# Kernel optimization log

Measured on AMD Instinct MI355X. Metric: run time of the kernel, lower is better.

The kernel has to match this reference:

```python
"""Hybrid decoder layer: macaron SwiGLU pair around a parallel-branch token-mixing block.

Per layer (pre-RMSNorm, plain residual adds):
  x = x + 1/2 * SwiGLU_1(RMSNorm(x))
  h = RMSNorm(x); z = h @ W_in + b_in   (single combined projection, columns partitioned among
      attention q/k/v, mLSTM q/k/v/output-gate/input-gate/forget-gate and the two branch gates)
  y_attn  = SlidingWindowGQA_with_sinks(q_a, k_a, v_a) @ W_proj_attn     (NoPE, window 128)
  y_mlstm = mLSTM_chunkwise(conv+silu(q_m, k_m), v_m, gates) @ W_proj_mlstm
  x = x + (sigmoid(g_attn) * y_attn + sigmoid(g_mlstm) * y_mlstm) @ W_out
  x = x + 1/2 * SwiGLU_2(RMSNorm(x))
final: RMSNorm(x).
Input x: (BATCH, SEQ, D_MODEL) float32. Output: (BATCH, SEQ, D_MODEL).
"""
import jax, jax.numpy as jnp
from jax import lax

D_MODEL = 1024
BATCH = 4
SEQ = 4096
DEPTH = 1

ATTN_HEAD_DIM = 64
ATTN_HEADS = D_MODEL // ATTN_HEAD_DIM
ATTN_KV_HEADS = ATTN_HEADS // 4
ATTN_GROUP = ATTN_HEADS // ATTN_KV_HEADS
WINDOW = 128

MLSTM_HEADS = 8
MLSTM_V_DIM = D_MODEL // MLSTM_HEADS
MLSTM_QK_DIM = MLSTM_V_DIM // 2
MLSTM_CHUNK = 64
CONV_WIDTH = 4
GATE_SOFTCAP = 15.0

D_FF = ((8 * D_MODEL // 3 + 127) // 128) * 128
FFN_RESIDUAL_WEIGHT = 0.5
NORM_EPS = 1e-6

SZ_AQ = ATTN_HEADS * ATTN_HEAD_DIM
SZ_AK = ATTN_KV_HEADS * ATTN_HEAD_DIM
SZ_AV = ATTN_KV_HEADS * ATTN_HEAD_DIM
SZ_MQ = MLSTM_HEADS * MLSTM_QK_DIM
SZ_MK = MLSTM_HEADS * MLSTM_QK_DIM
SZ_MV = MLSTM_HEADS * MLSTM_V_DIM
SZ_MO = MLSTM_HEADS * MLSTM_V_DIM
SZ_MI = MLSTM_HEADS
SZ_MF = MLSTM_HEADS
SZ_GATES = 2 * D_MODEL
SPLIT_POINTS = (
    SZ_AQ,
    SZ_AQ + SZ_AK,
    SZ_AQ + SZ_AK + SZ_AV,
    SZ_AQ + SZ_AK + SZ_AV + SZ_MQ,
    SZ_AQ + SZ_AK + SZ_AV + SZ_MQ + SZ_MK,
    SZ_AQ + SZ_AK + SZ_AV + SZ_MQ + SZ_MK + SZ_MV,
    SZ_AQ + SZ_AK + SZ_AV + SZ_MQ + SZ_MK + SZ_MV + SZ_MO,
    SZ_AQ + SZ_AK + SZ_AV + SZ_MQ + SZ_MK + SZ_MV + SZ_MO + SZ_MI,
    SZ_AQ + SZ_AK + SZ_AV + SZ_MQ + SZ_MK + SZ_MV + SZ_MO + SZ_MI + SZ_MF,
)
F_OFFSET = SPLIT_POINTS[7]
IN_WIDTH = SPLIT_POINTS[8] + SZ_GATES


def rms_norm(x, g):
    xf = x.astype(jnp.float32)
    y = xf * lax.rsqrt(jnp.mean(xf * xf, axis=-1, keepdims=True) + NORM_EPS)
    return (y * g.astype(jnp.float32)).astype(x.dtype)


def swiglu(x, w_gate, w_up, w_down):
    return (jax.nn.silu(x @ w_gate) * (x @ w_up)) @ w_down


def causal_depthwise_conv(x, w):
    s = x.shape[1]
    xp = jnp.pad(x, ((0, 0), (CONV_WIDTH - 1, 0), (0, 0)))
    out = xp[:, 0:s] * w[0]
    for j in range(1, CONV_WIDTH):
        out = out + xp[:, j:j + s] * w[j]
    return out


def sliding_window_attention(q, k, v, sinks):
    b, s = q.shape[0], q.shape[1]
    nb = s // WINDOW
    qb = q.reshape(b, nb, WINDOW, ATTN_KV_HEADS, ATTN_GROUP, ATTN_HEAD_DIM)

    def band(t):
        tp = jnp.pad(t, ((0, 0), (WINDOW, 0), (0, 0), (0, 0)))
        tp = tp.reshape(b, nb + 1, WINDOW, ATTN_KV_HEADS, ATTN_HEAD_DIM)
        return jnp.concatenate([tp[:, :-1], tp[:, 1:]], axis=2)

    kb, vb = band(k), band(v)
    scale = ATTN_HEAD_DIM ** -0.5
    scores = jnp.einsum('bnqhgd,bnkhd->bhgnqk', qb, kb).astype(jnp.float32) * scale
    qi = jnp.arange(WINDOW)[:, None]
    kj = jnp.arange(2 * WINDOW)[None, :]
    in_window = (kj > qi) & (kj <= qi + WINDOW)
    is_pad = (jnp.arange(nb)[:, None, None] == 0) & (kj < WINDOW)[None]
    valid = in_window[None] & ~is_pad
    scores = jnp.where(valid, scores, -jnp.inf)
    sink = jnp.broadcast_to(
        sinks.astype(jnp.float32).reshape(ATTN_KV_HEADS, ATTN_GROUP)[None, :, :, None, None, None],
        scores.shape[:-1] + (1,))
    probs = jax.nn.softmax(jnp.concatenate([scores, sink], axis=-1), axis=-1)[..., :-1]
    out = jnp.einsum('bhgnqk,bnkhd->bnqhgd', probs.astype(v.dtype), vb)
    return out.reshape(b, s, ATTN_HEADS * ATTN_HEAD_DIM)


def mlstm_chunkwise(q, k, v, i_pre, f_pre):
    b, s = q.shape[0], q.shape[1]
    nc = s // MLSTM_CHUNK
    f32 = jnp.float32

    def to_chunks(t):
        return t.astype(f32).reshape(b, nc, MLSTM_CHUNK, MLSTM_HEADS, t.shape[-1]).transpose(1, 0, 3, 2, 4)

    def gate_chunks(t):
        return t.astype(f32).reshape(b, nc, MLSTM_CHUNK, MLSTM_HEADS).transpose(1, 0, 3, 2)

    qc, kc, vc = to_chunks(q), to_chunks(k), to_chunks(v)
    ic = gate_chunks(i_pre)
    lfc = jax.nn.log_sigmoid(gate_chunks(f_pre))
    causal = jnp.tril(jnp.ones((MLSTM_CHUNK, MLSTM_CHUNK), dtype=bool))

    def step(carry, inp):
        c_prev, n_prev, m_prev = carry
        q_, k_, v_, i_, lf_ = inp
        cum = jnp.cumsum(lf_, axis=-1)
        logw = cum[..., :, None] - cum[..., None, :] + i_[..., None, :]
        logw = jnp.where(causal, logw, -jnp.inf)
        log_inter = cum + m_prev[..., None]
        m_t = jnp.maximum(log_inter, jnp.max(logw, axis=-1))
        w_intra = jnp.exp(logw - m_t[..., None])
        w_inter = jnp.exp(log_inter - m_t)
        sc = jnp.einsum('bhtd,bhsd->bhts', q_, k_) * w_intra
        num = jnp.einsum('bhts,bhsv->bhtv', sc, v_) + w_inter[..., None] * jnp.einsum('bhtd,bhdv->bhtv', q_, c_prev)
        den = jnp.sum(sc, axis=-1) + w_inter * jnp.einsum('bhtd,bhd->bht', q_, n_prev)
        h = num / jnp.maximum(jnp.abs(den), jnp.exp(-m_t))[..., None]
        total = cum[..., -1]
        log_k = total[..., None] - cum + i_
        m_new = jnp.maximum(total + m_prev, jnp.max(log_k, axis=-1))
        wk = jnp.exp(log_k - m_new[..., None])
        decay = jnp.exp(total + m_prev - m_new)
        c_new = decay[..., None, None] * c_prev + jnp.einsum('bhs,bhsd,bhsv->bhdv', wk, k_, v_)
        n_new = decay[..., None] * n_prev + jnp.einsum('bhs,bhsd->bhd', wk, k_)
        return (c_new, n_new, m_new), h

    init = (jnp.zeros((b, MLSTM_HEADS, MLSTM_QK_DIM, MLSTM_V_DIM), f32),
            jnp.zeros((b, MLSTM_HEADS, MLSTM_QK_DIM), f32),
            jnp.zeros((b, MLSTM_HEADS), f32))
    _, hs = lax.scan(step, init, (qc, kc, vc, ic, lfc))
    return hs.transpose(1, 0, 3, 2, 4).reshape(b, s, MLSTM_HEADS, MLSTM_V_DIM)


def softcap(t):
    return GATE_SOFTCAP * jnp.tanh(t / GATE_SOFTCAP)


def setup_inputs(seed: int = 0) -> dict:
    key = jax.random.key(seed)
    ks = jax.random.split(key, 24)
    f32 = jnp.float32

    def dense(k, fan_in, fan_out):
        return jax.random.normal(k, (DEPTH, fan_in, fan_out), f32) * fan_in ** -0.5

    def gain(k, shape):
        return 1.0 + 0.05 * jax.random.normal(k, shape, f32)

    b_in = 0.02 * jax.random.normal(ks[7], (DEPTH, IN_WIDTH), f32)
    f_bias = jnp.linspace(3.0, 6.0, MLSTM_HEADS, dtype=f32)
    b_in = b_in.at[:, F_OFFSET:F_OFFSET + SZ_MF].add(f_bias)
    return {
        "x": jax.random.normal(ks[0], (BATCH, SEQ, D_MODEL), f32),
        "ffn1_norm": gain(ks[1], (DEPTH, D_MODEL)),
        "ffn1_w_gate": dense(ks[2], D_MODEL, D_FF),
        "ffn1_w_up": dense(ks[3], D_MODEL, D_FF),
        "ffn1_w_down": dense(ks[4], D_FF, D_MODEL),
        "mix_norm": gain(ks[5], (DEPTH, D_MODEL)),
        "w_in": dense(ks[6], D_MODEL, IN_WIDTH),
        "b_in": b_in,
        "attn_sinks": 0.5 * jax.random.normal(ks[8], (DEPTH, ATTN_HEADS), f32),
        "mlstm_conv": jax.random.normal(ks[9], (DEPTH, CONV_WIDTH, SZ_MQ + SZ_MK), f32) * CONV_WIDTH ** -0.5,
        "mlstm_head_norm": gain(ks[10], (DEPTH, MLSTM_HEADS, MLSTM_V_DIM)),
        "w_proj_attn": dense(ks[11], SZ_AQ, D_MODEL),
        "w_proj_mlstm": dense(ks[12], SZ_MV, D_MODEL),
        "w_out": dense(ks[13], D_MODEL, D_MODEL),
        "ffn2_norm": gain(ks[14], (DEPTH, D_MODEL)),
        "ffn2_w_gate": dense(ks[15], D_MODEL, D_FF),
        "ffn2_w_up": dense(ks[16], D_MODEL, D_FF),
        "ffn2_w_down": dense(ks[17], D_FF, D_MODEL),
        "final_norm": gain(ks[18], (D_MODEL,)),
    }


def reference(x, ffn1_norm, ffn1_w_gate, ffn1_w_up, ffn1_w_down, mix_norm, w_in, b_in,
              attn_sinks, mlstm_conv, mlstm_head_norm, w_proj_attn, w_proj_mlstm, w_out,
              ffn2_norm, ffn2_w_gate, ffn2_w_up, ffn2_w_down, final_norm):
    b, s, _ = x.shape
    for l in range(DEPTH):
        h = rms_norm(x, ffn1_norm[l])
        x = x + FFN_RESIDUAL_WEIGHT * swiglu(h, ffn1_w_gate[l], ffn1_w_up[l], ffn1_w_down[l])

        h = rms_norm(x, mix_norm[l])
        z = h @ w_in[l] + b_in[l]
        a_q, a_k, a_v, m_q, m_k, m_v, m_o, m_i, m_f, g_pre = jnp.split(z, SPLIT_POINTS, axis=-1)

        y_attn = sliding_window_attention(
            a_q.reshape(b, s, ATTN_HEADS, ATTN_HEAD_DIM),
            a_k.reshape(b, s, ATTN_KV_HEADS, ATTN_HEAD_DIM),
            a_v.reshape(b, s, ATTN_KV_HEADS, ATTN_HEAD_DIM),
            attn_sinks[l]) @ w_proj_attn[l]

        qk = jax.nn.silu(causal_depthwise_conv(jnp.concatenate([m_q, m_k], axis=-1), mlstm_conv[l]))
        mq = qk[..., :SZ_MQ].reshape(b, s, MLSTM_HEADS, MLSTM_QK_DIM)
        mk = qk[..., SZ_MQ:].reshape(b, s, MLSTM_HEADS, MLSTM_QK_DIM) * MLSTM_QK_DIM ** -0.5
        mv = m_v.reshape(b, s, MLSTM_HEADS, MLSTM_V_DIM)
        hm = mlstm_chunkwise(mq, mk, mv,
                             softcap(m_i.astype(jnp.float32)), softcap(m_f.astype(jnp.float32)))
        hm = rms_norm(hm, mlstm_head_norm[l]).reshape(b, s, SZ_MV)
        hm = (jax.nn.sigmoid(m_o.astype(jnp.float32)) * hm).astype(x.dtype)
        y_mlstm = hm @ w_proj_mlstm[l]

        gates = jax.nn.sigmoid(g_pre.astype(jnp.float32)).astype(x.dtype).reshape(b, s, 2, D_MODEL)
        merged = gates[:, :, 0] * y_attn + gates[:, :, 1] * y_mlstm
        x = x + merged @ w_out[l]

        h = rms_norm(x, ffn2_norm[l])
        x = x + FFN_RESIDUAL_WEIGHT * swiglu(h, ffn2_w_gate[l], ffn2_w_up[l], ffn2_w_down[l])
    return rms_norm(x, final_norm)
```

## Files before the change

kernel.hip:

```cpp
#include <hip/hip_runtime.h>
#include <cstdio>
#include <cstdint>
namespace pg8 {
#define PG8_LAS __attribute__((address_space(3)))
typedef unsigned short bf16_t;
typedef short bf16x8 __attribute__((ext_vector_type(8)));
typedef float f32x4 __attribute__((ext_vector_type(4)));
typedef unsigned u32x4 __attribute__((ext_vector_type(4)));
typedef unsigned u32x2 __attribute__((ext_vector_type(2)));
constexpr int BM = 256, BK = 64, HALF = 128, HTB = HALF * BK * 2  , STAGE_BYTES = 8 * HTB, NXCD = 8, WGM = 8;
constexpr float RMS_EPS = 1e-6f;

__host__ __device__ __forceinline__ int lds_byte(int r, int c) { const int st = (r >> 4) * 2 + (c >> 5), rr = r & 15, cc = c & 31, ob = rr * 64 + cc * 2; return st * 1024 + (ob ^ (((ob >> 9) & 1) << 5)); }
__host__ __device__ __forceinline__ void stage_rc(int b, int& R, int& C) { const int st = b / 1024, sb = b % 1024, swz = sb ^ (((sb >> 9) & 1) << 5); R = (st >> 1) * 16 + swz / 64; C = (st & 1) * 32 + (swz % 64) / 2; }
__host__ __device__ __forceinline__ int perm32(int rho) { const int n = rho >> 4, i = rho & 15; return 8 * (i >> 2) + 4 * n + (i & 3); }

struct Unit { int pm, pn; };
struct Gemm { const bf16_t* A; const bf16_t* A2; const bf16_t* Bt; int lda, ldb, K, ksplit; };

struct StaticOrder {
    int nM, nN, nwg, G, c;
    __host__ __device__ void init(int M, int N, int G_, int c_) { nM = M / BM; nN = N / BM; nwg = nM * nN; G = G_; c = c_; }
    __host__ __device__ bool next(int i, Unit& u) const {
        const long L = (long)i * G + c; if (L >= nwg) return false;
        int wgid = (int)L; { const int q = nwg / NXCD, r = nwg % NXCD, xcd = wgid % NXCD, off = wgid / NXCD; wgid = (xcd < r ? xcd * (q + 1) : r * (q + 1) + (xcd - r) * q) + off; }
        const int nig = WGM * nN, gid = wgid / nig, fm = gid * WGM, gsz = (nM - fm) < WGM ? (nM - fm) : WGM;
        u.pm = fm + ((wgid % nig) % gsz); u.pn = (wgid % nig) / gsz; return true;
    }
    __device__ __forceinline__ void a_ready(const Unit&) const {}
    __device__ __forceinline__ void done(const Unit&) const {}
};

typedef float f32x2_t __attribute__((ext_vector_type(2))); typedef __bf16 bf16x2_t __attribute__((ext_vector_type(2)));
__device__ __forceinline__ unsigned cvt_pk_bf16(float lo, float hi) { f32x2_t v = {lo, hi}; bf16x2_t b = __builtin_convertvector(v, bf16x2_t); return __builtin_bit_cast(unsigned, b); }
__device__ __forceinline__ float fast_sigmoid(float x) { return __builtin_amdgcn_rcpf(1.0f + __builtin_amdgcn_exp2f(-1.4426950408889634f * x)); }
__device__ __forceinline__ float rstd_of(float ssq) { return __builtin_amdgcn_rsqf(ssq * (1.0f / 1024.0f) + RMS_EPS); }

struct EpiSwiglu {
    static constexpr bool PERM = true, HAS_MID = false;
    bf16_t* O; int ldo; const float* ssq;
    __device__ __forceinline__ void operator()(const f32x4 (&acc)[2][2][4][2], const Unit& u, int wr, int wc, int fr, int fq) const {
        const int row0 = u.pm * BM + wr * 64 + fr, col0 = u.pn * HALF + wc * 32 + 8 * fq;
#pragma unroll
        for (int ai = 0; ai < 2; ++ai)
#pragma unroll
            for (int m = 0; m < 4; ++m) {
                const int r = row0 + ai * HALF + m * 16; const float rs = rstd_of(ssq[r]);
                float o[8];
#pragma unroll
                for (int n = 0; n < 2; ++n)
#pragma unroll
                    for (int j = 0; j < 4; ++j) { const float gv = acc[ai][0][m][n][j] * rs, uv = acc[ai][1][m][n][j] * rs; o[4 * n + j] = gv * fast_sigmoid(gv) * uv; }
                u32x4 w; w.x = cvt_pk_bf16(o[0], o[1]); w.y = cvt_pk_bf16(o[2], o[3]); w.z = cvt_pk_bf16(o[4], o[5]); w.w = cvt_pk_bf16(o[6], o[7]);
                *(u32x4*)(O + (size_t)r * ldo + col0) = w;
            }
    }
};
struct EpiRes {
    static constexpr bool PERM = false, HAS_MID = false;
    const float* R; float* X; bf16_t* Xb; float* ssq; float alpha;
    __device__ __forceinline__ void operator()(const f32x4 (&acc)[2][2][4][2], const Unit& u, int wr, int wc, int fr, int fq) const {
        const int row0 = u.pm * BM + wr * 64 + fr, col0 = u.pn * BM + wc * 32 + 4 * fq;
#pragma unroll
        for (int ai = 0; ai < 2; ++ai)
#pragma unroll
            for (int m = 0; m < 4; ++m) {
                const int r = row0 + ai * HALF + m * 16; float sq = 0.f;
#pragma unroll
                for (int bj = 0; bj < 2; ++bj)
#pragma unroll
                    for (int n = 0; n < 2; ++n) {
                        const size_t off = (size_t)r * 1024 + col0 + bj * HALF + n * 16;
                        const f32x4 x = *(const f32x4*)(R + off) + acc[ai][bj][m][n] * alpha;
                        *(f32x4*)(X + off) = x; sq += (x[0] * x[0] + x[1] * x[1]) + (x[2] * x[2] + x[3] * x[3]);
                        if (Xb) { u32x2 w; w.x = cvt_pk_bf16(x[0], x[1]); w.y = cvt_pk_bf16(x[2], x[3]); *(u32x2*)(Xb + off) = w; }
                    }
                sq += __shfl_xor(sq, 16); sq += __shfl_xor(sq, 32);
                if (fq == 0) atomicAdd(ssq + r, sq);
            }
    }
};
struct EpiWin {
    static constexpr bool PERM = true, HAS_MID = false;
    bf16_t* Z; int ldz; float* IF; const float* bias; const float* ssq;
    __device__ __forceinline__ void operator()(const f32x4 (&acc)[2][2][4][2], const Unit& u, int wr, int wc, int fr, int fq) const {
        const int row0 = u.pm * BM + wr * 64 + fr, cw = wc * 32 + 8 * fq;
        const bool ztile = u.pn < 18;
#pragma unroll
        for (int ai = 0; ai < 2; ++ai)
#pragma unroll
            for (int m = 0; m < 4; ++m) {
                const int r = row0 + ai * HALF + m * 16; const float rs = rstd_of(ssq[r]);
#pragma unroll
                for (int bj = 0; bj < 2; ++bj) {
                    const int c = u.pn * BM + bj * HALF + cw;
                    const f32x4 v0 = acc[ai][bj][m][0] * rs + *(const f32x4*)(bias + c), v1 = acc[ai][bj][m][1] * rs + *(const f32x4*)(bias + c + 4);
                    if (ztile) { u32x4 w; w.x = cvt_pk_bf16(v0[0], v0[1]); w.y = cvt_pk_bf16(v0[2], v0[3]); w.z = cvt_pk_bf16(v1[0], v1[1]); w.w = cvt_pk_bf16(v1[2], v1[3]);
                        *(u32x4*)(Z + (size_t)r * ldz + c) = w; }
                    else if (bj == 0 && cw < 16) { *(f32x4*)(IF + (size_t)r * 16 + cw) = v0; *(f32x4*)(IF + (size_t)r * 16 + cw + 4) = v1; }
                }
            }
    }
};
struct EpiGate {
    static constexpr bool PERM = true, HAS_MID = false;
    bf16_t* Z; int ldz, off0, off1; const float* bias; const float* ssq;
    __device__ __forceinline__ void operator()(const f32x4 (&acc)[2][2][4][2], const Unit& u, int wr, int wc, int fr, int fq) const {
        const int row0 = u.pm * BM + wr * 64 + fr, cw = wc * 32 + 8 * fq;
        const int cdst0 = (u.pn < 4 ? off0 : off1) + (u.pn & 3) * BM;
#pragma unroll
        for (int ai = 0; ai < 2; ++ai)
#pragma unroll
            for (int m = 0; m < 4; ++m) {
                const int r = row0 + ai * HALF + m * 16; const float rs = rstd_of(ssq[r]);
#pragma unroll
                for (int bj = 0; bj < 2; ++bj) {
                    const int c = u.pn * BM + bj * HALF + cw;
                    const f32x4 v0 = acc[ai][bj][m][0] * rs + *(const f32x4*)(bias + c), v1 = acc[ai][bj][m][1] * rs + *(const f32x4*)(bias + c + 4);
                    u32x4 w; w.x = cvt_pk_bf16(fast_sigmoid(v0[0]), fast_sigmoid(v0[1])); w.y = cvt_pk_bf16(fast_sigmoid(v0[2]), fast_sigmoid(v0[3]));
                    w.z = cvt_pk_bf16(fast_sigmoid(v1[0]), fast_sigmoid(v1[1])); w.w = cvt_pk_bf16(fast_sigmoid(v1[2]), fast_sigmoid(v1[3]));
                    *(u32x4*)(Z + (size_t)r * ldz + cdst0 + bj * HALF + cw) = w;
                }
            }
    }
};
struct EpiProj {
    static constexpr bool PERM = true, HAS_MID = true;
    const bf16_t* Z; int ldz, off0, off1; bf16_t* O;
    __device__ __forceinline__ static float bfl(unsigned w) { return __builtin_bit_cast(float, w << 16); }
    __device__ __forceinline__ static float bfh(unsigned w) { return __builtin_bit_cast(float, w & 0xffff0000u); }
    __device__ __forceinline__ void mid(f32x4 (&acc)[2][2][4][2], const Unit& u, int wr, int wc, int fr, int fq) const {
        unsigned base = (unsigned)((u.pm * BM + wr * 64 + fr) * ldz + u.pn * BM + wc * 32 + 8 * fq) * 2u; asm volatile("" : "+v"(base));
        const char* zb = (const char*)Z;
#pragma unroll
        for (int ai = 0; ai < 2; ++ai)
#pragma unroll
            for (int m = 0; m < 4; ++m) {
#pragma unroll
                for (int bj = 0; bj < 2; ++bj) {
                    const unsigned o = base + (unsigned)(((ai * HALF + m * 16) * ldz + bj * HALF) * 2);
                    const u32x4 a = *(const u32x4*)(zb + o + (unsigned)(off0 * 2)), b = *(const u32x4*)(zb + o + (unsigned)(off1 * 2));
#pragma unroll
                    for (int q = 0; q < 4; ++q) {
                        const float rl = bfl(a[q]) * __builtin_amdgcn_rcpf(fmaxf(bfl(b[q]), 1e-30f)), rh = bfh(a[q]) * __builtin_amdgcn_rcpf(fmaxf(bfh(b[q]), 1e-30f));
                        acc[ai][bj][m][q >> 1][(q & 1) * 2] *= rl; acc[ai][bj][m][q >> 1][(q & 1) * 2 + 1] *= rh;
                    }
                    asm volatile("" ::: "memory");
                }
            }
    }
    __device__ __forceinline__ void operator()(const f32x4 (&acc)[2][2][4][2], const Unit& u, int wr, int wc, int fr, int fq) const {
        const int row0 = u.pm * BM + wr * 64 + fr, cw = wc * 32 + 8 * fq;
#pragma unroll
        for (int ai = 0; ai < 2; ++ai)
#pragma unroll
            for (int m = 0; m < 4; ++m) {
                const int r = row0 + ai * HALF + m * 16;
#pragma unroll
                for (int bj = 0; bj < 2; ++bj) {
                    const int c = u.pn * BM + bj * HALF + cw;
                    const u32x4 b = *(const u32x4*)(Z + (size_t)r * ldz + off1 + c);
                    u32x4 w;
#pragma unroll
                    for (int q = 0; q < 4; ++q) w[q] = cvt_pk_bf16(acc[ai][bj][m][q >> 1][(q & 1) * 2] * fmaxf(bfl(b[q]), 1e-30f), acc[ai][bj][m][q >> 1][(q & 1) * 2 + 1] * fmaxf(bfh(b[q]), 1e-30f));
                    *(u32x4*)(O + (size_t)r * 1024 + c) = w;
                    asm volatile("" ::: "memory");
                }
            }
    }
};
template <class Epi, class Sched, bool ALIGN_EPI = false, bool SP2 = false>
__device__ __forceinline__ void gemm_phase(PG8_LAS unsigned char* lds, const Gemm g, const Sched& S, const Epi& E) {
    const int tid = threadIdx.x, wid = __builtin_amdgcn_readfirstlane(tid >> 6), lane = tid & 63, wr = wid >> 2, wc = wid & 3, fr = lane & 15, fq = lane >> 4;
    const int K = g.K, nt = K / BK;
    unsigned voffA[2], voffB[2];
#pragma unroll
    for (int i = 0; i < 2; ++i) { int R, C; stage_rc(tid * 16 + i * 8192, R, C); const int Rb = Epi::PERM ? ((R & ~31) + perm32(R & 31)) : R;
        voffA[i] = (unsigned)(R * g.lda + C) * 2u; voffB[i] = (unsigned)(Rb * g.ldb + C) * 2u; }
    const size_t kstep = (size_t)(BK * 2);
    const size_t hstepA = (size_t)HALF * g.lda * 2, hstepB = (size_t)HALF * g.ldb * 2;
    const size_t tstepA = 2 * hstepA, tstepB = 2 * hstepB;
    const unsigned ldsw = (unsigned)wid * 1024u;
    const int aoff = lds_byte(wr * 64 + fr, fq * 8), boff = lds_byte(wc * 32 + fr, fq * 8);
#define PG8_SA(b, h) (((b) * 2 + (h)) * HTB)
#define PG8_SB(b, h) ((4 + (b) * 2 + (h)) * HTB)
#define PG8_STAGE(bufoff, gbase, voff) do { _Pragma("unroll") for (int _i = 0; _i < 2; ++_i) \
        __builtin_amdgcn_global_load_lds((const unsigned*)((const char*)(gbase) + (voff)[_i]), (PG8_LAS unsigned*)(lds + (bufoff) + ldsw + _i * 8192), 16, 0, 0); } while (0)
#define PG8_LDA(dst, b, h) do { _Pragma("unroll") for (int m = 0; m < 4; ++m) _Pragma("unroll") for (int k = 0; k < 2; ++k) dst[m][k] = *(const PG8_LAS bf16x8*)(lds + PG8_SA(b, h) + aoff + m * 2048 + k * 1024); } while (0)
#define PG8_LDB(dst, b, h) do { _Pragma("unroll") for (int n = 0; n < 2; ++n) _Pragma("unroll") for (int k = 0; k < 2; ++k) dst[n][k] = *(const PG8_LAS bf16x8*)(lds + PG8_SB(b, h) + boff + n * 2048 + k * 1024); } while (0)
#define PG8_MMA(ai, bj, At, Bt) do { __builtin_amdgcn_s_setprio(1); _Pragma("unroll") for (int m = 0; m < 4; ++m) _Pragma("unroll") for (int n = 0; n < 2; ++n) _Pragma("unroll") for (int k = 0; k < 2; ++k) \
        acc[ai][bj][m][n] = __builtin_amdgcn_mfma_f32_16x16x32_bf16(Bt[n][k], At[m][k], acc[ai][bj][m][n], 0, 0, 0); __builtin_amdgcn_s_setprio(0); } while (0)
#define PG8_WAIT_V(n) asm volatile("s_waitcnt vmcnt(" #n ")" ::: "memory")
#define PG8_WAIT_L(n) asm volatile("s_waitcnt lgkmcnt(" #n ")" ::: "memory")
#define PG8_BAR __builtin_amdgcn_s_barrier()
#define PG8_SCHED __builtin_amdgcn_sched_barrier(0)
    Unit cur, nxt; int ui = 0;
    if (!S.next(0, cur)) return;
    f32x4 acc[2][2][4][2];
#pragma unroll
    for (int a = 0; a < 2; ++a)
#pragma unroll
        for (int b = 0; b < 2; ++b)
#pragma unroll
            for (int m = 0; m < 4; ++m)
#pragma unroll
                for (int n = 0; n < 2; ++n) acc[a][b][m][n] = (f32x4){0.f, 0.f, 0.f, 0.f};
    bf16x8 At[4][2], B0[2][2], B1[2][2];
    const char* cA = (const char*)g.A + (size_t)cur.pm * tstepA; const char* cA2 = (const char*)g.A2 + (size_t)cur.pm * tstepA; const char* cB = (const char*)g.Bt + (size_t)cur.pn * tstepB;
    S.a_ready(cur);
    if constexpr (SP2) {
        PG8_STAGE(PG8_SB(0, 0), cB, voffB); PG8_STAGE(PG8_SB(0, 1), cB + hstepB, voffB); PG8_STAGE(PG8_SA(0, 0), cA, voffA); PG8_STAGE(PG8_SA(0, 1), cA + hstepA, voffA);
        if (wr == 1) PG8_BAR;
        PG8_WAIT_V(2); PG8_BAR;
        PG8_STAGE(PG8_SB(1, 0), cB + kstep, voffB); PG8_STAGE(PG8_SA(1, 0), cA + kstep, voffA); PG8_STAGE(PG8_SB(1, 1), cB + hstepB + kstep, voffB);
        PG8_WAIT_V(6); PG8_BAR;
    } else {
        PG8_STAGE(PG8_SB(0, 0), cB, voffB); PG8_STAGE(PG8_SA(0, 0), cA, voffA); PG8_STAGE(PG8_SB(0, 1), cB + hstepB, voffB); PG8_STAGE(PG8_SA(0, 1), cA + hstepA, voffA);
        if (wr == 1) PG8_BAR;
        PG8_WAIT_V(4); PG8_BAR;
        PG8_STAGE(PG8_SB(1, 0), cB + kstep, voffB); PG8_STAGE(PG8_SA(1, 0), cA + kstep, voffA); PG8_STAGE(PG8_SB(1, 1), cB + hstepB + kstep, voffB);
        PG8_WAIT_V(6); PG8_BAR;
    }
    for (;;) {
        const bool has_next = S.next(ui + 1, nxt);
        const char* nA = has_next ? (const char*)g.A + (size_t)nxt.pm * tstepA : cA; const char* nA2 = has_next ? (const char*)g.A2 + (size_t)nxt.pm * tstepA : cA2; const char* nB = has_next ? (const char*)g.Bt + (size_t)nxt.pn * tstepB : cB;
        for (int t = 0; t < nt; t += 2) {
            const bool last = (t == nt - 2);
            if constexpr (Epi::HAS_MID) { if (t == g.ksplit) E.mid(acc, cur, wr, wc, fr, fq); }
            const char* a1 = ((t + 1) < g.ksplit ? cA : cA2) + (size_t)(t + 1) * kstep;
            const char* a2 = last ? nA : ((t + 2) < g.ksplit ? cA : cA2) + (size_t)(t + 2) * kstep; const char* b2 = last ? nB : cB + (size_t)(t + 2) * kstep;
            const char* a3 = a2 + kstep; const char* b3 = b2 + kstep;
            if (last && has_next) S.a_ready(nxt);
            if constexpr (SP2) {
            PG8_LDB(B0, 0, 0); PG8_LDB(B1, 0, 1); PG8_SCHED; PG8_LDA(At, 0, 0); PG8_STAGE(PG8_SA(1, 1), a1 + hstepA, voffA);
            PG8_WAIT_V(8); PG8_WAIT_L(0); PG8_BAR; PG8_MMA(0, 0, At, B0); PG8_MMA(0, 1, At, B1); PG8_BAR; PG8_SCHED;
            PG8_LDA(At, 0, 1); PG8_STAGE(PG8_SB(0, 0), b2, voffB); PG8_STAGE(PG8_SB(0, 1), b2 + hstepB, voffB); PG8_STAGE(PG8_SA(0, 0), a2, voffA);
            PG8_WAIT_V(8); PG8_WAIT_L(0); PG8_BAR; PG8_MMA(1, 0, At, B0); PG8_MMA(1, 1, At, B1); PG8_BAR; PG8_SCHED;
            PG8_LDB(B0, 1, 0); PG8_LDB(B1, 1, 1); PG8_SCHED; PG8_LDA(At, 1, 0); PG8_STAGE(PG8_SA(0, 1), a2 + hstepA, voffA);
            PG8_WAIT_V(8); PG8_WAIT_L(0); PG8_BAR; PG8_MMA(0, 0, At, B0); PG8_MMA(0, 1, At, B1); PG8_BAR; PG8_SCHED;
            PG8_LDA(At, 1, 1); PG8_STAGE(PG8_SB(1, 0), b3, voffB); PG8_STAGE(PG8_SB(1, 1), b3 + hstepB, voffB); PG8_STAGE(PG8_SA(1, 0), a3, voffA);
            PG8_WAIT_V(8); PG8_WAIT_L(0); PG8_BAR; PG8_MMA(1, 0, At, B0); PG8_MMA(1, 1, At, B1); PG8_BAR; PG8_SCHED;
            } else {
            PG8_LDB(B0, 0, 0); PG8_SCHED; PG8_LDA(At, 0, 0); PG8_STAGE(PG8_SA(1, 1), a1 + hstepA, voffA);
            PG8_WAIT_L(8); PG8_BAR; PG8_WAIT_L(0); PG8_MMA(0, 0, At, B0); PG8_BAR; PG8_SCHED;
            PG8_LDB(B1, 0, 1); PG8_STAGE(PG8_SB(0, 0), b2, voffB);
            PG8_BAR; PG8_WAIT_L(0); PG8_MMA(0, 1, At, B1); PG8_BAR;
            PG8_LDA(At, 0, 1); PG8_STAGE(PG8_SA(0, 0), a2, voffA);
            PG8_BAR; PG8_WAIT_L(0); PG8_MMA(1, 0, At, B0); PG8_BAR; PG8_SCHED;
            PG8_STAGE(PG8_SB(0, 1), b2 + hstepB, voffB);
            PG8_WAIT_V(6); PG8_BAR; PG8_MMA(1, 1, At, B1); PG8_BAR;
            PG8_LDB(B0, 1, 0); PG8_SCHED; PG8_LDA(At, 1, 0); PG8_STAGE(PG8_SA(0, 1), a2 + hstepA, voffA);
            PG8_WAIT_L(8); PG8_BAR; PG8_WAIT_L(0); PG8_MMA(0, 0, At, B0); PG8_BAR; PG8_SCHED;
            PG8_LDB(B1, 1, 1); PG8_STAGE(PG8_SB(1, 0), b3, voffB);
            PG8_BAR; PG8_WAIT_L(0); PG8_MMA(0, 1, At, B1); PG8_BAR;
            PG8_LDA(At, 1, 1); PG8_STAGE(PG8_SA(1, 0), a3, voffA);
            PG8_BAR; PG8_WAIT_L(0); PG8_MMA(1, 0, At, B0); PG8_BAR; PG8_SCHED;
            PG8_STAGE(PG8_SB(1, 1), b3 + hstepB, voffB);
            PG8_WAIT_V(6); PG8_BAR; PG8_MMA(1, 1, At, B1); PG8_BAR;
            }
        }
        if constexpr (ALIGN_EPI) { if (wr == 0) PG8_BAR; }
        E(acc, cur, wr, wc, fr, fq); S.done(cur);
        if (!has_next) break;
#pragma unroll
        for (int a = 0; a < 2; ++a)
#pragma unroll
            for (int b = 0; b < 2; ++b)
#pragma unroll
                for (int m = 0; m < 4; ++m)
#pragma unroll
                    for (int n = 0; n < 2; ++n) acc[a][b][m][n] = (f32x4){0.f, 0.f, 0.f, 0.f};
        cur = nxt; cA = nA; cA2 = nA2; cB = nB; ++ui;
        if constexpr (ALIGN_EPI) { if (wr == 1) PG8_BAR; }
    }
    PG8_WAIT_V(0);
    if constexpr (!ALIGN_EPI) { if (wr == 0) PG8_BAR; }
    PG8_BAR;

#undef PG8_SA
#undef PG8_SB
#undef PG8_STAGE
#undef PG8_LDA
#undef PG8_LDB
#undef PG8_MMA
#undef PG8_WAIT_V
#undef PG8_WAIT_L
#undef PG8_BAR
#undef PG8_SCHED
}
}

constexpr int NWAVES = 8;
constexpr int BATCH = 4, SEQ = 4096, DM = 1024, M = BATCH * SEQ, FF = 2816, INW = 6672;
constexpr int NGU = 2 * FF;
constexpr int ZP = 4608;
constexpr int NWIN = 4864;
constexpr int NZREAL = 4624;
constexpr size_t MiB = 1u << 20;
constexpr size_t WS_CTL = 0, CTL_ZERO_BYTES = 1 * MiB;
constexpr size_t WS_BIN = 1 * MiB, WS_BG = WS_BIN + 32768;
constexpr size_t WS_WG = 2 * MiB, WS_WPROJ = 6 * MiB, WS_WOUT = 10 * MiB, WS_WGU2 = 12 * MiB, WS_WD2 = 23 * MiB;
constexpr size_t WS_ST = 29 * MiB;
constexpr size_t WS_WGU1 = 29 * MiB, WS_WD1 = 40 * MiB, WS_WIN = WS_WD1 + 5767168;
constexpr size_t WS_XB = 61 * MiB;
constexpr size_t WS_BIG = 93 * MiB;
constexpr size_t WS_IF = 237 * MiB;
constexpr size_t WS_END = 240 * MiB;
static_assert(WS_WIN + (size_t)NWIN * 1024 * 2 <= WS_XB && WS_ST + 32 * MiB <= WS_XB && WS_WD2 + (size_t)1024 * FF * 2 <= WS_ST, "ws map");
constexpr int CW_BAR = 4096;
constexpr size_t CTL_SSQ = 512 * 1024;
constexpr int RING_OFF = 0, RING_BYTES = 131072;
constexpr int LDSCTL_OFF = 151552, MISC_OFF = LDSCTL_OFF + 320;
constexpr int LDS_BYTES = 155648;

#define GAS __attribute__((address_space(1)))
#define LAS __attribute__((address_space(3)))
typedef unsigned short bf16;
typedef unsigned v4u __attribute__((ext_vector_type(4)));
typedef unsigned v2u __attribute__((ext_vector_type(2)));
typedef float f32x4 __attribute__((ext_vector_type(4)));
typedef short bf16x8 __attribute__((ext_vector_type(8)));
typedef GAS unsigned gu32;
#define RLX_AGENT __ATOMIC_RELAXED, __HIP_MEMORY_SCOPE_AGENT
#define LDS_WAIT() asm volatile("s_waitcnt lgkmcnt(0)" ::: "memory")
#define VM_WAIT() asm volatile("s_waitcnt vmcnt(0)" ::: "memory")
__device__ __forceinline__ unsigned f2bf(float f) { unsigned u = __builtin_bit_cast(unsigned, f); return (u + 0x7fffu + ((u >> 16) & 1u)) >> 16; }
__device__ __forceinline__ unsigned pk2(float lo, float hi) { return f2bf(lo) | (f2bf(hi) << 16); }
__device__ __forceinline__ float bf2f(unsigned short b) { return __builtin_bit_cast(float, (unsigned)b << 16); }

#define XB_TMO      128
#define XB_XCNT(j)  (256  + 64 * (j))
#define XB_XSUB(j)  (1280 + 64 * (j))
#define XB_XGEN(j)  (2304 + 64 * (j))
#define XB_TOP      3328
#define XB_TOPGEN   3392
#define XCD_BAR_WORDS 3456
#define XB_SPIN_CAP (1u << 23)
__device__ __forceinline__ unsigned xb_ld(unsigned* p)              { return __hip_atomic_load(p, __ATOMIC_RELAXED, __HIP_MEMORY_SCOPE_AGENT); }
__device__ __forceinline__ unsigned xb_add(unsigned* p, unsigned v) { return __hip_atomic_fetch_add(p, v, __ATOMIC_RELAXED, __HIP_MEMORY_SCOPE_AGENT); }
__device__ __forceinline__ unsigned xb_xcc_id() { return (unsigned)__builtin_amdgcn_s_getreg((3 << 11) | 20) & 0xFu; }
#define XB_SPIN(cond, bar) do { unsigned _sp = 0; while (cond) { __builtin_amdgcn_s_sleep(1); \
    if ((++_sp & 255u) == 0u) { if (xb_ld(&(bar)[XB_TMO])) break; if (_sp > XB_SPIN_CAP) { atomicAdd(&(bar)[XB_TMO], 1u); break; } } } } while (0)
struct XcdBarrier { unsigned* bar; unsigned x; volatile LAS unsigned* st; };
__device__ __forceinline__ XcdBarrier xcd_barrier_post(unsigned* bar, volatile LAS unsigned* st) {
    XcdBarrier b; b.bar = bar; b.x = xb_xcc_id(); b.st = st;
    if (threadIdx.x == 0) (void)xb_add(&bar[XB_XCNT(b.x)], 1u);
    return b;
}
__device__ __forceinline__ void xcd_barrier_complete(unsigned* bar, unsigned x, unsigned& nloc, unsigned& nx) {
    const unsigned G = gridDim.x * gridDim.y * gridDim.z;
    unsigned sum, cnt, mine, sp = 0u;
    for (;;) {
        sum = 0u; cnt = 0u; mine = 0u;
#pragma unroll
        for (unsigned j = 0; j < 16; ++j) { const unsigned c = xb_ld(&bar[XB_XCNT(j)]); sum += c; cnt += (c > 0u) ? 1u : 0u; mine = (j == x) ? c : mine; }
        if (sum == G) break;
        __builtin_amdgcn_s_sleep(1);
        if ((++sp & 255u) == 0u) { if (xb_ld(&bar[XB_TMO])) break; if (sp > XB_SPIN_CAP) { atomicAdd(&bar[XB_TMO], 1u); break; } }
    }
    nloc = mine > 0u ? mine : 1u; nx = cnt > 0u ? cnt : 1u;
}
__device__ __forceinline__ void xcd_barrier(const XcdBarrier& b) {
    asm volatile("s_waitcnt vmcnt(0)" ::: "memory");
    __syncthreads();
    if (threadIdx.x == 0) {
        unsigned* bar = b.bar;
        __builtin_amdgcn_s_waitcnt(0);
        unsigned nloc = b.st[0], nx = b.st[1];
        if (nloc == 0u) { xcd_barrier_complete(bar, b.x, nloc, nx); b.st[0] = nloc; b.st[1] = nx; }
        const unsigned old = xb_add(&bar[XB_XSUB(b.x)], 1u);
        const unsigned gen = old / nloc;
        if (old + 1u == (gen + 1u) * nloc) {
            __builtin_amdgcn_fence(__ATOMIC_RELEASE, "agent");
            asm volatile("s_waitcnt vmcnt(0)" ::: "memory");
            const unsigned og = xb_add(&bar[XB_TOP], 1u);
            const unsigned tg = og / nx;
            if (og + 1u == (tg + 1u) * nx) xb_add(&bar[XB_TOPGEN], 1u);
            else XB_SPIN(xb_ld(&bar[XB_TOPGEN]) == tg, bar);
            __builtin_amdgcn_fence(__ATOMIC_ACQUIRE, "agent");
            xb_add(&bar[XB_XGEN(b.x)], 1u);
            asm volatile("s_waitcnt vmcnt(0)" ::: "memory");
        } else {
            XB_SPIN(xb_ld(&bar[XB_XGEN(b.x)]) == gen, bar);
            __builtin_amdgcn_fence(__ATOMIC_ACQUIRE, "agent");
            asm volatile("s_waitcnt vmcnt(0)" ::: "memory");
        }
    }
    __syncthreads();
}

__device__ __forceinline__ float wave_sum(float v) {
#pragma unroll
    for (int o = 1; o < 64; o <<= 1) v += __shfl_xor(v, o);
    return v;
}
template <class RowMap>
__device__ __forceinline__ void transpose_item(const float* W, int N, const float* g, LAS float* scr, int item, int lane, const RowMap& rm) {
    const int nblk = (N + 31) / 32, kb = item / nblk, nb = item % nblk, k0 = 64 * kb, n0 = 32 * nb;
    const int nl = lane & 31, nsrc = n0 + nl;
#pragma unroll 8
    for (int i = 0; i < 32; ++i) { const int kk = 2 * i + (lane >> 5); float v = nsrc < N ? W[(size_t)(k0 + kk) * N + nsrc] : 0.f; if (g) v *= g[k0 + kk]; scr[kk * 33 + nl] = v; }
    LDS_WAIT(); asm volatile("" ::: "memory");
    const int c = lane & 7;
#pragma unroll
    for (int j = 0; j < 4; ++j) { const int n = (lane >> 3) + 8 * j; const LAS float* s = scr + (8 * c) * 33 + n;
        v4u o; o.x = pk2(s[0 * 33], s[1 * 33]); o.y = pk2(s[2 * 33], s[3 * 33]); o.z = pk2(s[4 * 33], s[5 * 33]); o.w = pk2(s[6 * 33], s[7 * 33]);
        if (n0 + n < N) *(GAS v4u*)(rm(n0 + n) + k0 + 8 * c) = o; }
    LDS_WAIT(); asm volatile("" ::: "memory");
}
struct RmGate { bf16* W; __device__ __forceinline__ bf16* operator()(int n) const { return W + (size_t)(256 * (n >> 7) + (n & 127)) * 1024; } };
struct RmUp   { bf16* W; __device__ __forceinline__ bf16* operator()(int n) const { return W + (size_t)(256 * (n >> 7) + 128 + (n & 127)) * 1024; } };
struct RmLin  { bf16* W; int ld, koff; __device__ __forceinline__ bf16* operator()(int n) const { return W + (size_t)n * ld + koff; } };
struct RmWin  { bf16* Win; bf16* Wg; __device__ __forceinline__ bf16* operator()(int n) const { return n < NZREAL ? Win + (size_t)n * 1024 : Wg + (size_t)(n - NZREAL) * 1024; } };


namespace nv {
constexpr int S = 4096, AH = 16, AKV = 4, HD = 64, WIN_ = 128, MH = 8, CH = 64;
constexpr float EPS = 1e-6f, CAP = 15.0f;
__device__ __forceinline__ float sigmoidf_(float x) { return 1.0f / (1.0f + expf(-x)); }
__device__ __forceinline__ float siluf_(float x) { return x / (1.0f + expf(-x)); }
__device__ __forceinline__ float ld(const bf16* p) { return bf2f(*p); }
__device__ __forceinline__ void st(bf16* p, float v) { *p = (bf16)f2bf(v); }
__device__ __forceinline__ void attn_item(bf16* Z, const float* sinks, int w, int lane) {
    const int r = w / AH, hq = w % AH, hk = hq / (AH / AKV), t = r % S, rb = r - t;
    const float q = ld(Z + (size_t)r * ZP + hq * HD + lane);
    float m = sinks[hq], l = 1.0f, acc = 0.f;
    const int j0 = t - (WIN_ - 1) < 0 ? 0 : t - (WIN_ - 1);
    for (int j = j0; j <= t; ++j) {
        const float kv = ld(Z + (size_t)(rb + j) * ZP + 1024 + hk * HD + lane);
        const float s = wave_sum(q * kv) * 0.125f;
        const float mn = fmaxf(m, s), f = expf(m - mn), p = expf(s - mn);
        l = l * f + p; acc = acc * f + p * ld(Z + (size_t)(rb + j) * ZP + 1280 + hk * HD + lane); m = mn;
    }
    st(Z + (size_t)r * ZP + hq * HD + lane, acc / l);
}
__device__ __forceinline__ void conv_item(const bf16* Z, const float* cw, bf16* qk, int idx) {
    const int r = idx >> 10, c = idx & 1023, t = r % S;
    float a = 0.f;
#pragma unroll
    for (int j = 0; j < 4; ++j) { const int tt = t - 3 + j; if (tt >= 0) a += ld(Z + (size_t)(r - 3 + j) * ZP + 1536 + c) * cw[j * 1024 + c]; }
    a = siluf_(a); if (c >= 512) a *= 0.125f;
    st(qk + (size_t)r * 1024 + c, a);
}
constexpr int MLSTM_LDS = (64 * 128 * 3 + 64 * 65 * 3 + 64 * 6 + 8 + 64) * 4;
__device__ __forceinline__ void mlstm_seq(bf16* Z, const float* IF, const bf16* qk, const float* hnorm, int bh, LAS float* sm) {
    LAS float* Cs = sm; LAS float* qs = Cs + 64 * 128; LAS float* ks = qs + 64 * 65; LAS float* vs = ks + 64 * 65; LAS float* Ss = vs + 64 * 128; LAS float* ns = Ss + 64 * 65;
    LAS float* ig = ns + 64; LAS float* cum = ig + 64; LAS float* mt = cum + 64; LAS float* wint = mt + 64; LAS float* wk = wint + 64; LAS float* hs = wk + 64; LAS float* sc = hs + 64 * 128; LAS float* den = sc + 8;
    const int h = bh % MH, b = bh / MH, tid = threadIdx.x;
    for (int i = tid; i < 64 * 128; i += 512) Cs[i] = 0.f;
    if (tid < 64) ns[tid] = 0.f;
    if (tid == 0) sc[0] = 0.f;
    __syncthreads();
    for (int c = 0; c < S / CH; ++c) {
        const size_t r0 = (size_t)b * S + c * CH;
        for (int i = tid; i < 64 * 64; i += 512) { const int t = i >> 6, d = i & 63; qs[t * 65 + d] = ld(qk + (r0 + t) * 1024 + h * 64 + d); ks[t * 65 + d] = ld(qk + (r0 + t) * 1024 + 512 + h * 64 + d); }
        for (int i = tid; i < 64 * 128; i += 512) { const int t = i >> 7, v = i & 127; vs[i] = ld(Z + (r0 + t) * ZP + 2560 + h * 128 + v); }
        if (tid < 64) {
            const float ip = IF[(r0 + tid) * 16 + h], fp = IF[(r0 + tid) * 16 + 8 + h];
            ig[tid] = CAP * tanhf(ip / CAP);
            const float fc = CAP * tanhf(fp / CAP);
            cum[tid] = fc >= 0.f ? -log1pf(expf(-fc)) : fc - log1pf(expf(fc));
        }
        __syncthreads();
        if (tid == 0) { float a = 0.f; for (int t = 0; t < 64; ++t) { a += cum[t]; cum[t] = a; } }
        __syncthreads();
        const float m_prev = sc[0];
        if (tid < 64) {
            float mx = -INFINITY;
            for (int s = 0; s <= tid; ++s) mx = fmaxf(mx, cum[tid] - cum[s] + ig[s]);
            const float li = cum[tid] + m_prev, m = fmaxf(li, mx);
            mt[tid] = m; wint[tid] = expf(li - m);
        }
        if (tid == 64) {
            const float total = cum[63]; float mx = -INFINITY;
            for (int s = 0; s < 64; ++s) mx = fmaxf(mx, total - cum[s] + ig[s]);
            const float mn = fmaxf(total + m_prev, mx);
            sc[1] = mn; sc[2] = expf(total + m_prev - mn);
        }
        __syncthreads();
        if (tid < 64) wk[tid] = expf(cum[63] - cum[tid] + ig[tid] - sc[1]);
        for (int i = tid; i < 64 * 64; i += 512) {
            const int t = i >> 6, s = i & 63; float v = 0.f;
            if (s <= t) { float d = 0.f; for (int k = 0; k < 64; ++k) d = fmaf(qs[t * 65 + k], ks[s * 65 + k], d); v = d * expf(cum[t] - cum[s] + ig[s] - mt[t]); }
            Ss[t * 65 + s] = v;
        }
        __syncthreads();
        if (tid < 64) { float d = 0.f; for (int s = 0; s < 64; ++s) d += Ss[tid * 65 + s]; float qn = 0.f; for (int k = 0; k < 64; ++k) qn = fmaf(qs[tid * 65 + k], ns[k], qn);
            d += wint[tid] * qn; den[tid] = fmaxf(fabsf(d), expf(-mt[tid])); }
        __syncthreads();
        for (int i = tid; i < 64 * 128; i += 512) {
            const int t = i >> 7, v = i & 127; float a = 0.f, bq = 0.f;
            for (int s = 0; s <= t; ++s) a = fmaf(Ss[t * 65 + s], vs[s * 128 + v], a);
            for (int k = 0; k < 64; ++k) bq = fmaf(qs[t * 65 + k], Cs[k * 128 + v], bq);
            hs[i] = (a + wint[t] * bq) / den[t];
        }
        __syncthreads();
        for (int i = tid; i < 64 * 128; i += 512) {
            const int d = i >> 7, v = i & 127; float a = 0.f;
            for (int s = 0; s < 64; ++s) a = fmaf(wk[s] * ks[s * 65 + d], vs[s * 128 + v], a);
            Cs[i] = sc[2] * Cs[i] + a;
        }
        if (tid < 64) { float a = 0.f; for (int s = 0; s < 64; ++s) a = fmaf(wk[s], ks[s * 65 + tid], a); ns[tid] = sc[2] * ns[tid] + a; }
        {
            const int wv = tid >> 6, lane = tid & 63;
            for (int t = wv; t < 64; t += 8) {
                const float a = hs[t * 128 + lane], bb = hs[t * 128 + 64 + lane];
                const float rr = rsqrtf(wave_sum(a * a + bb * bb) * (1.0f / 128.0f) + EPS);
                bf16* zr = Z + (r0 + t) * ZP;
                st(zr + 2560 + h * 128 + lane, sigmoidf_(ld(zr + 3584 + h * 128 + lane)) * a * rr * hnorm[h * 128 + lane]);
                st(zr + 2560 + h * 128 + 64 + lane, sigmoidf_(ld(zr + 3584 + h * 128 + 64 + lane)) * bb * rr * hnorm[h * 128 + 64 + lane]);
            }
        }
        __syncthreads();
        if (tid == 0) sc[0] = sc[1];
        __syncthreads();
    }
}
}

namespace att {
typedef float f32x16 __attribute__((ext_vector_type(16)));
typedef short s16x4 __attribute__((ext_vector_type(4)));
constexpr int KSTR = 144, VSTR = 192, STG_STR = 144;
constexpr int LDS_K = 0, LDS_V = 256 * KSTR, LDS_STG = LDS_V + 256 * VSTR, LDS_END = LDS_STG + 8 * 32 * STG_STR;
__device__ __forceinline__ s16x4 tr_read(LAS const unsigned char* p) { return __builtin_bit_cast(s16x4, __builtin_amdgcn_ds_read_tr16_b64_v4i16((LAS s16x4*)p)); }
__device__ __forceinline__ unsigned pk_bf16(float lo, float hi) { return pg8::cvt_pk_bf16(lo, hi); }

__device__ __forceinline__ void attn_unit(bf16* Z, const float* sinks, int b, int hkv, int qb, LAS unsigned char* lds) {
    const int tid = threadIdx.x, lane = tid & 63, wave = __builtin_amdgcn_readfirstlane(tid >> 6), c = lane & 31, hi = lane >> 5;
    const int q0 = qb * 128; const size_t rowbase = (size_t)b * SEQ;
#pragma unroll
    for (int i = 0; i < 4; ++i) {
        const int idx = tid + 512 * i, kk = idx >> 3, ch = idx & 7, pos = q0 - 128 + kk;
        v4u kv = (v4u){0u, 0u, 0u, 0u}, vv = (v4u){0u, 0u, 0u, 0u};
        if (pos >= 0) { const bf16* zr = Z + (rowbase + pos) * ZP + hkv * 64 + ch * 8; kv = *(const v4u*)(zr + 1024); vv = *(const v4u*)(zr + 1280); }
        *(LAS v4u*)(lds + LDS_K + kk * KSTR + ch * 16) = kv;
        *(LAS v4u*)(lds + LDS_V + kk * VSTR + ch * 16) = vv;
    }
    __syncthreads();
    const int hq = hkv * 4 + (wave >> 1);
    const float sink8 = sinks[hq] * 8.0f;
    const float cs = 0.125f * 1.4426950408889634f;
#pragma unroll 1
    for (int blk = 0; blk < 2; ++blk) {
        const int i32 = 2 * (wave & 1) + blk, qs = q0 + 32 * i32;
        bf16* qrow = Z + (rowbase + qs + c) * ZP + hq * 64;
        bf16x8 qf[4];
#pragma unroll
        for (int s = 0; s < 4; ++s) qf[s] = *(const bf16x8*)(qrow + 16 * s + 8 * hi);
        f32x16 st[5];
#pragma unroll
        for (int j = 0; j < 5; ++j) {
            LAS const unsigned char* kb = lds + LDS_K + (32 * i32 + 32 * j + c) * KSTR + hi * 16;
            f32x16 acc = {};
#pragma unroll
            for (int s = 0; s < 4; ++s) { const bf16x8 kf = *(LAS const bf16x8*)(kb + s * 32); acc = __builtin_amdgcn_mfma_f32_32x32x16_bf16(kf, qf[s], acc, 0, 0, 0); }
            st[j] = acc;
        }
#pragma unroll
        for (int r = 0; r < 16; ++r) {
            const int rr = (r & 3) + 8 * (r >> 2) + 4 * hi;
            if (!(rr > c)) st[0][r] = -INFINITY;
            if (!(rr <= c)) st[4][r] = -INFINITY;
        }
        if (qb == 0) {
#pragma unroll
            for (int j = 0; j < 5; ++j)
#pragma unroll
                for (int r = 0; r < 16; ++r) { const int rr = (r & 3) + 8 * (r >> 2) + 4 * hi; if (32 * i32 + 32 * j + rr < 128) st[j][r] = -INFINITY; }
        }
        float m = sink8;
#pragma unroll
        for (int j = 0; j < 5; ++j)
#pragma unroll
            for (int r = 0; r < 16; ++r) m = fmaxf(m, st[j][r]);
        m = fmaxf(m, __shfl_xor(m, 32));
        const float mb = m * cs; float sum = 0.f;
        bf16x8 pf[5][2];
#pragma unroll
        for (int j = 0; j < 5; ++j) {
            float p[16];
#pragma unroll
            for (int r = 0; r < 16; ++r) { p[r] = __builtin_amdgcn_exp2f(st[j][r] * cs - mb); sum += p[r]; }
#pragma unroll
            for (int s = 0; s < 2; ++s) { v4u w; w.x = pk_bf16(p[8 * s], p[8 * s + 1]); w.y = pk_bf16(p[8 * s + 2], p[8 * s + 3]); w.z = pk_bf16(p[8 * s + 4], p[8 * s + 5]); w.w = pk_bf16(p[8 * s + 6], p[8 * s + 7]);
                pf[j][s] = __builtin_bit_cast(bf16x8, w); }
        }
        sum += __shfl_xor(sum, 32);
        sum += __builtin_amdgcn_exp2f(sink8 * cs - mb);
        f32x16 ot[2] = {};
        const int g16 = (lane >> 4) & 1, q4 = (lane & 15) >> 2, p4 = lane & 3;
        LAS const unsigned char* vb = lds + LDS_V + (32 * i32 + 4 * hi + q4) * VSTR + (16 * g16 + 4 * p4) * 2;
#pragma unroll
        for (int j = 0; j < 5; ++j)
#pragma unroll
            for (int s = 0; s < 2; ++s)
#pragma unroll
                for (int db = 0; db < 2; ++db) {
                    const s16x4 lo = tr_read(vb + (32 * j + 16 * s) * VSTR + db * 64), hh = tr_read(vb + (32 * j + 16 * s + 8) * VSTR + db * 64);
                    const bf16x8 vf = (bf16x8){lo[0], lo[1], lo[2], lo[3], hh[0], hh[1], hh[2], hh[3]};
                    ot[db] = __builtin_amdgcn_mfma_f32_32x32x16_bf16(vf, pf[j][s], ot[db], 0, 0, 0);
                }
        const float inv = __builtin_amdgcn_rcpf(sum);
        LAS unsigned char* stg = lds + LDS_STG + wave * (32 * STG_STR);
#pragma unroll
        for (int db = 0; db < 2; ++db)
#pragma unroll
            for (int g = 0; g < 4; ++g) {
                v2u w; w.x = pk_bf16(ot[db][4 * g] * inv, ot[db][4 * g + 1] * inv); w.y = pk_bf16(ot[db][4 * g + 2] * inv, ot[db][4 * g + 3] * inv);
                *(LAS v2u*)(stg + c * STG_STR + (32 * db + 8 * g + 4 * hi) * 2) = w;
            }
        LDS_WAIT(); asm volatile("" ::: "memory");
#pragma unroll
        for (int it = 0; it < 4; ++it) {
            const int row = it * 8 + (lane >> 3), chn = lane & 7;
            const v4u v = *(LAS const v4u*)(stg + row * STG_STR + chn * 16);
            *(v4u*)(Z + (rowbase + qs + row) * ZP + hq * 64 + chn * 8) = v;
        }
        LDS_WAIT(); asm volatile("" ::: "memory");
    }
    __syncthreads();
}
}

namespace ml {
using att::f32x16; using att::s16x4; using att::tr_read; using att::pk_bf16;
constexpr int QSTR = 144, KWSTR = 192, VSTR = 320, CSTR = 144, HSTR = 528;
constexpr float LOG2E = 1.4426950408889634f;
__device__ __forceinline__ float logsig(float x) { return x >= 0.f ? -log1pf(expf(-x)) : x - log1pf(expf(x)); }
__device__ __forceinline__ float fexp(float x) { return __builtin_amdgcn_exp2f(x * LOG2E); }
__device__ __forceinline__ float bflo(unsigned w) { return __builtin_bit_cast(float, w << 16); }
__device__ __forceinline__ float bfhi(unsigned w) { return __builtin_bit_cast(float, w & 0xffff0000u); }
__device__ __forceinline__ void gates(const float* IF, size_t r0, int h, int lane, float& cum, float& g, float& pm) {
    const float zi = IF[(r0 + lane) * 16 + h], zf = IF[(r0 + lane) * 16 + 8 + h];
    const float ig = 15.0f * tanhf(zi * (1.0f / 15.0f)), fc = 15.0f * tanhf(zf * (1.0f / 15.0f));
    float cs = logsig(fc);
#pragma unroll
    for (int o = 1; o < 64; o <<= 1) { const float t = __shfl_up(cs, o); if (lane >= o) cs += t; }
    cum = cs; g = ig - cs; float p = g;
#pragma unroll
    for (int o = 1; o < 64; o <<= 1) { const float t = __shfl_up(p, o); if (lane >= o) p = fmaxf(p, t); }
    pm = p;
}
__device__ __forceinline__ void conv8(const bf16* Z, size_t row, int tpos, int col, const float* cw, int cwc, float (&o)[8]) {
    float a[8];
#pragma unroll
    for (int e = 0; e < 8; ++e) a[e] = 0.f;
#pragma unroll
    for (int j = 0; j < 4; ++j) {
        if (tpos - 3 + j >= 0) {
            const v4u x = *(const v4u*)(Z + (row - 3 + j) * ZP + col);
            const f32x4 w0 = *(const f32x4*)(cw + j * 1024 + cwc), w1 = *(const f32x4*)(cw + j * 1024 + cwc + 4);
            a[0] += bflo(x.x) * w0[0]; a[1] += bfhi(x.x) * w0[1]; a[2] += bflo(x.y) * w0[2]; a[3] += bfhi(x.y) * w0[3];
            a[4] += bflo(x.z) * w1[0]; a[5] += bfhi(x.z) * w1[1]; a[6] += bflo(x.w) * w1[2]; a[7] += bfhi(x.w) * w1[3];
        }
    }
#pragma unroll
    for (int e = 0; e < 8; ++e) o[e] = a[e] * pg8::fast_sigmoid(a[e]);
}
__device__ __forceinline__ v4u pack8(const float (&o)[8]) { v4u w; w.x = pk_bf16(o[0], o[1]); w.y = pk_bf16(o[2], o[3]); w.z = pk_bf16(o[4], o[5]); w.w = pk_bf16(o[6], o[7]); return w; }

constexpr int A_KW = 0, A_V = 64 * KWSTR, A_END = A_V + 64 * VSTR;
__device__ __forceinline__ void phaseA_unit(const bf16* Z, const float* IF, const float* cw, bf16* CT, float* NL, float* SCAL, int u, LAS unsigned char* lds) {
    const int tid = threadIdx.x, lane = tid & 63, wave = __builtin_amdgcn_readfirstlane(tid >> 6), c = lane & 31, hi = lane >> 5;
    const int h = (u >> 6) & 7, b = u >> 9, cc = u & 63; const size_t r0 = (size_t)b * SEQ + cc * 64;
    float cum, g, pm; gates(IF, r0, h, lane, cum, g, pm);
    const float P = __shfl(pm, 63), total = __shfl(cum, 63);
    const float wkv = fexp(g - P);
    if (tid == 0) { SCAL[u * 4] = total; SCAL[u * 4 + 1] = P; }
    {
        const int t = tid >> 3, ch8 = tid & 7; const float wk_t = __shfl(wkv, wave * 8 + (lane >> 3)) * 0.125f;
        float kf[8]; conv8(Z, r0 + t, cc * 64 + t, 2048 + h * 64 + ch8 * 8, cw, 512 + h * 64 + ch8 * 8, kf);
#pragma unroll
        for (int e = 0; e < 8; ++e) kf[e] *= wk_t;
        *(LAS v4u*)(lds + A_KW + t * KWSTR + ch8 * 16) = pack8(kf);
    }
#pragma unroll
    for (int i = 0; i < 2; ++i) { const int idx = tid + 512 * i, tt = idx >> 4, chv = idx & 15;
        *(LAS v4u*)(lds + A_V + tt * VSTR + chv * 16) = *(const v4u*)(Z + (r0 + tt) * ZP + 2560 + h * 128 + chv * 8); }
    __syncthreads();
    const int db = wave >> 2, vb = wave & 3, g16 = (lane >> 4) & 1, q4 = (lane & 15) >> 2, p4 = lane & 3;
    f32x16 acc = {};
    LAS const unsigned char* ka = lds + A_KW + (8 * hi + q4) * KWSTR + (32 * db + 16 * g16 + 4 * p4) * 2;
    LAS const unsigned char* va = lds + A_V + (8 * hi + q4) * VSTR + (32 * vb + 16 * g16 + 4 * p4) * 2;
#pragma unroll
    for (int ks = 0; ks < 4; ++ks) {
        const s16x4 a0 = tr_read(ka + (16 * ks) * KWSTR), a1 = tr_read(ka + (16 * ks + 4) * KWSTR);
        const s16x4 b0 = tr_read(va + (16 * ks) * VSTR), b1 = tr_read(va + (16 * ks + 4) * VSTR);
        acc = __builtin_amdgcn_mfma_f32_32x32x16_bf16((bf16x8){a0[0], a0[1], a0[2], a0[3], a1[0], a1[1], a1[2], a1[3]}, (bf16x8){b0[0], b0[1], b0[2], b0[3], b1[0], b1[1], b1[2], b1[3]}, acc, 0, 0, 0);
    }
    bf16* crow = CT + ((size_t)u * 128 + 32 * vb + c) * 64 + 32 * db + 4 * hi;
#pragma unroll
    for (int gq = 0; gq < 4; ++gq) { v2u w; w.x = pk_bf16(acc[4 * gq], acc[4 * gq + 1]); w.y = pk_bf16(acc[4 * gq + 2], acc[4 * gq + 3]); *(v2u*)(crow + 8 * gq) = w; }
    if (tid < 64) { float s = 0.f;
#pragma unroll 8
        for (int sidx = 0; sidx < 64; ++sidx) s += bf2f(*(LAS const unsigned short*)(lds + A_KW + sidx * KWSTR + tid * 2));
        NL[u * 64 + tid] = s; }
    __syncthreads();
}

__device__ __forceinline__ void scan_phase(bf16* CT, float* NL, float* SCAL, int bx, int G, int tid) {
    for (int gid = bx * 512 + tid; gid < 32 * 4096; gid += G * 512) {
        const int bh = gid >> 12, e2 = gid & 4095, u0 = bh * 64;
        unsigned* p = (unsigned*)CT + (size_t)u0 * 4096 + e2;
        float s0 = 0.f, s1 = 0.f, sn = 0.f, m = 0.f;
#pragma unroll 8
        for (int cidx = 0; cidx < 64; ++cidx) {
            const unsigned w = p[(size_t)cidx * 4096];
            const float tot = SCAL[(u0 + cidx) * 4], P = SCAL[(u0 + cidx) * 4 + 1];
            const float Mx = fmaxf(m, P), dec = fexp(m - Mx), ee = fexp(P - Mx);
            p[(size_t)cidx * 4096] = pk_bf16(s0, s1);
            s0 = dec * s0 + ee * bflo(w); s1 = dec * s1 + ee * bfhi(w);
            if (e2 < 64) { float* np = NL + (u0 + cidx) * 64 + e2; const float nl = *np; *np = sn; sn = dec * sn + ee * nl; }
            if (e2 == 0) SCAL[(u0 + cidx) * 4 + 2] = m;
            m = tot + Mx;
        }
    }
}

constexpr int C_Q = 0, C_K = C_Q + 64 * QSTR, C_V = C_K + 64 * QSTR, C_C = C_V + 64 * VSTR, C_H = C_C + 128 * CSTR, C_G = C_H + 64 * HSTR, C_N = C_G + 256, C_RED = C_N + 256, C_END = C_RED + 1024;
__device__ __forceinline__ void phaseC_unit(bf16* Z, const float* IF, const float* cw, const bf16* CT, const float* NL, const float* SCAL, const float* gn, int u, LAS unsigned char* lds) {
    const int tid = threadIdx.x, lane = tid & 63, wave = __builtin_amdgcn_readfirstlane(tid >> 6), c = lane & 31, hi = lane >> 5;
    const int h = (u >> 6) & 7, b = u >> 9, cc = u & 63; const size_t r0 = (size_t)b * SEQ + cc * 64;
    float cum, g, pm; gates(IF, r0, h, lane, cum, g, pm);
    const float m_prev = SCAL[u * 4 + 2];
    const float Mt = fmaxf(m_prev, pm), wint = fexp(m_prev - Mt), flo = fexp(-(cum + Mt));
    if (wave == 0) *(LAS float*)(lds + C_G + lane * 4) = g;
    {
        const int t = tid >> 3, ch8 = tid & 7; float f[8];
        conv8(Z, r0 + t, cc * 64 + t, 1536 + h * 64 + ch8 * 8, cw, h * 64 + ch8 * 8, f);
        *(LAS v4u*)(lds + C_Q + t * QSTR + ch8 * 16) = pack8(f);
        conv8(Z, r0 + t, cc * 64 + t, 2048 + h * 64 + ch8 * 8, cw, 512 + h * 64 + ch8 * 8, f);
#pragma unroll
        for (int e = 0; e < 8; ++e) f[e] *= 0.125f;
        *(LAS v4u*)(lds + C_K + t * QSTR + ch8 * 16) = pack8(f);
    }
#pragma unroll
    for (int i = 0; i < 2; ++i) { const int idx = tid + 512 * i, tt = idx >> 4, chv = idx & 15;
        *(LAS v4u*)(lds + C_V + tt * VSTR + chv * 16) = *(const v4u*)(Z + (r0 + tt) * ZP + 2560 + h * 128 + chv * 8); }
#pragma unroll
    for (int i = 0; i < 2; ++i) { const int idx = tid + 512 * i, vv = idx >> 3, ch = idx & 7;
        *(LAS v4u*)(lds + C_C + vv * CSTR + ch * 16) = *(const v4u*)(CT + ((size_t)u * 128 + vv) * 64 + ch * 8); }
    if (tid < 64) *(LAS float*)(lds + C_N + tid * 4) = NL[u * 64 + tid];
    __syncthreads();
    const int tb = wave >> 2, vb = wave & 3, g16 = (lane >> 4) & 1, q4 = (lane & 15) >> 2, p4 = lane & 3;
    const float Mt_c = __shfl(Mt, 32 * tb + c), wint_c = __shfl(wint, 32 * tb + c), flo_c = __shfl(flo, 32 * tb + c);
    bf16x8 qf[4];
#pragma unroll
    for (int ks = 0; ks < 4; ++ks) qf[ks] = *(LAS const bf16x8*)(lds + C_Q + (32 * tb + c) * QSTR + (16 * ks + 8 * hi) * 2);
    f32x16 X[2]; float dsum = 0.f;
#pragma unroll
    for (int j = 0; j < 2; ++j) {
        X[j] = (f32x16){};
        if (j <= tb) {
            LAS const unsigned char* kb = lds + C_K + (32 * j + c) * QSTR + hi * 16;
#pragma unroll
            for (int ks = 0; ks < 4; ++ks) X[j] = __builtin_amdgcn_mfma_f32_32x32x16_bf16(*(LAS const bf16x8*)(kb + ks * 32), qf[ks], X[j], 0, 0, 0);
#pragma unroll
            for (int r = 0; r < 16; ++r) {
                const int s = 32 * j + (r & 3) + 8 * (r >> 2) + 4 * hi;
                const float gs = *(LAS const float*)(lds + C_G + s * 4);
                const float w = (s <= 32 * tb + c) ? fexp(gs - Mt_c) : 0.f;
                X[j][r] *= w; dsum += X[j][r];
            }
        }
    }
    dsum += __shfl_xor(dsum, 32);
    float qn = 0.f;
    {   LAS const unsigned char* qr = lds + C_Q + (32 * tb + c) * QSTR + hi * 64; LAS const float* nr = (LAS const float*)(lds + C_N) + 32 * hi;
#pragma unroll
        for (int k4 = 0; k4 < 4; ++k4) { const v4u x = *(LAS const v4u*)(qr + k4 * 16);
            qn += bflo(x.x) * nr[8 * k4] + bfhi(x.x) * nr[8 * k4 + 1] + bflo(x.y) * nr[8 * k4 + 2] + bfhi(x.y) * nr[8 * k4 + 3] + bflo(x.z) * nr[8 * k4 + 4] + bfhi(x.z) * nr[8 * k4 + 5] + bflo(x.w) * nr[8 * k4 + 6] + bfhi(x.w) * nr[8 * k4 + 7]; }
    }
    qn += __shfl_xor(qn, 32);
    const float den = dsum + wint_c * qn, inv = __builtin_amdgcn_rcpf(fmaxf(fabsf(den), flo_c));
    f32x16 acc = {};
#pragma unroll
    for (int ks = 0; ks < 4; ++ks) acc = __builtin_amdgcn_mfma_f32_32x32x16_bf16(*(LAS const bf16x8*)(lds + C_C + (32 * vb + c) * CSTR + (16 * ks + 8 * hi) * 2), qf[ks], acc, 0, 0, 0);
#pragma unroll
    for (int r = 0; r < 16; ++r) acc[r] *= wint_c;
    LAS const unsigned char* va = lds + C_V + (4 * hi + q4) * VSTR + (32 * vb + 16 * g16 + 4 * p4) * 2;
#pragma unroll
    for (int j = 0; j < 2; ++j) {
        if (j <= tb) {
#pragma unroll
            for (int s2 = 0; s2 < 2; ++s2) {
                const s16x4 a0 = tr_read(va + (32 * j + 16 * s2) * VSTR), a1 = tr_read(va + (32 * j + 16 * s2 + 8) * VSTR);
                v4u w; w.x = pk_bf16(X[j][8 * s2], X[j][8 * s2 + 1]); w.y = pk_bf16(X[j][8 * s2 + 2], X[j][8 * s2 + 3]); w.z = pk_bf16(X[j][8 * s2 + 4], X[j][8 * s2 + 5]); w.w = pk_bf16(X[j][8 * s2 + 6], X[j][8 * s2 + 7]);
                acc = __builtin_amdgcn_mfma_f32_32x32x16_bf16((bf16x8){a0[0], a0[1], a0[2], a0[3], a1[0], a1[1], a1[2], a1[3]}, __builtin_bit_cast(bf16x8, w), acc, 0, 0, 0);
            }
        }
    }
    float ss = 0.f;
#pragma unroll
    for (int r = 0; r < 16; ++r) { acc[r] *= inv; ss += acc[r] * acc[r]; }
    ss += __shfl_xor(ss, 32);
    if (hi == 0) *(LAS float*)(lds + C_RED + (vb * 64 + 32 * tb + c) * 4) = ss;
#pragma unroll
    for (int gq = 0; gq < 4; ++gq) *(LAS f32x4*)(lds + C_H + (32 * tb + c) * HSTR + (32 * vb + 8 * gq + 4 * hi) * 4) = (f32x4){acc[4 * gq], acc[4 * gq + 1], acc[4 * gq + 2], acc[4 * gq + 3]};
    __syncthreads();
#pragma unroll
    for (int i = 0; i < 2; ++i) {
        const int idx = tid + 512 * i, t = idx >> 4, ch = idx & 15;
        LAS const float* red = (LAS const float*)(lds + C_RED);
        const float tot = (red[t] + red[64 + t]) + (red[128 + t] + red[192 + t]);
        const float rs = __builtin_amdgcn_rsqf(tot * (1.0f / 128.0f) + 1e-6f);
        const f32x4 h0 = *(LAS const f32x4*)(lds + C_H + t * HSTR + ch * 32), h1 = *(LAS const f32x4*)(lds + C_H + t * HSTR + ch * 32 + 16);
        bf16* zr = Z + (r0 + t) * ZP + h * 128 + ch * 8;
        const v4u o = *(const v4u*)(zr + 3584);
        const f32x4 g0 = *(const f32x4*)(gn + h * 128 + ch * 8), g1 = *(const f32x4*)(gn + h * 128 + ch * 8 + 4);
        float f[8];
        f[0] = pg8::fast_sigmoid(bflo(o.x)) * h0[0] * rs * g0[0]; f[1] = pg8::fast_sigmoid(bfhi(o.x)) * h0[1] * rs * g0[1];
        f[2] = pg8::fast_sigmoid(bflo(o.y)) * h0[2] * rs * g0[2]; f[3] = pg8::fast_sigmoid(bfhi(o.y)) * h0[3] * rs * g0[3];
        f[4] = pg8::fast_sigmoid(bflo(o.z)) * h1[0] * rs * g1[0]; f[5] = pg8::fast_sigmoid(bfhi(o.z)) * h1[1] * rs * g1[1];
        f[6] = pg8::fast_sigmoid(bflo(o.w)) * h1[2] * rs * g1[2]; f[7] = pg8::fast_sigmoid(bfhi(o.w)) * h1[3] * rs * g1[3];
        *(v4u*)(zr + 2560) = pack8(f);
    }
    __syncthreads();
}
}

struct Args { const float* in[19]; float* out; unsigned char* ws; int ph_lo, ph_hi, use_bar, pad; };

__global__ void __launch_bounds__(NWAVES * 64, 2) mk_fwd(Args args) {
    extern __shared__ __attribute__((aligned(16))) unsigned char lds_raw[];
    LAS unsigned char* lds = (LAS unsigned char*)lds_raw;
    volatile LAS unsigned* MISC = (volatile LAS unsigned*)(lds + MISC_OFF);
    const int tid = threadIdx.x, lane = tid & 63, wave = __builtin_amdgcn_readfirstlane(tid >> 6);
    const int G = gridDim.x, bx = blockIdx.x, vcu = (G % 8 == 0) ? (bx % 8) * (G / 8) + bx / 8 : bx;
    unsigned char* ws = args.ws;
    gu32* ctl = (gu32*)(ws + WS_CTL);
    float* SSQ = (float*)(ws + WS_CTL + CTL_SSQ);
    const float* x = args.in[0];
    bf16 *WGU1 = (bf16*)(ws + WS_WGU1), *WD1 = (bf16*)(ws + WS_WD1), *WIN = (bf16*)(ws + WS_WIN), *WG = (bf16*)(ws + WS_WG), *WPROJ = (bf16*)(ws + WS_WPROJ),
         *WOUT = (bf16*)(ws + WS_WOUT), *WGU2 = (bf16*)(ws + WS_WGU2), *WD2 = (bf16*)(ws + WS_WD2);
    bf16 *XB = (bf16*)(ws + WS_XB), *BIG = (bf16*)(ws + WS_BIG);
    float *BIN = (float*)(ws + WS_BIN), *BG = (float*)(ws + WS_BG), *IFB = (float*)(ws + WS_IF);
    bf16* MG = (bf16*)(ws + WS_ST);
    float *NLB = (float*)(ws + WS_IF + 1 * MiB), *SCB = (float*)(ws + WS_IF + 1 * MiB + 524288);
    for (int u = tid; u < (LDS_BYTES - LDSCTL_OFF) / 4; u += NWAVES * 64) ((LAS unsigned*)(lds + LDSCTL_OFF))[u] = 0u;
    __syncthreads();
    XcdBarrier bar; bar.bar = (unsigned*)(ctl + CW_BAR); bar.x = 0; bar.st = nullptr;
    if (args.use_bar) bar = xcd_barrier_post((unsigned*)(ctl + CW_BAR), MISC + 8);
    const int lo = args.ph_lo, hi = args.ph_hi;
#define IN(k) (lo <= (k) && (k) < hi)
#define SEAM(k) do { if (IN(k) && IN((k) + 1)) xcd_barrier(bar); } while (0)

    if (IN(0)) {
        LAS float* scr = (LAS float*)(lds + RING_OFF + wave * 16384);
        const int gw = vcu * NWAVES + wave, NGW = G * NWAVES;
        constexpr int I_GU = 16 * (FF / 32), I_D = (FF / 64) * 32, I_WIN = 16 * ((INW + 31) / 32), I_SQ = 16 * 32;
        constexpr int NITEMS = 4 * I_GU + 2 * I_D + I_WIN + 3 * I_SQ;
        for (int it = gw; it < NITEMS; it += NGW) {
            int r = it;
            if (r < I_GU) { transpose_item(args.in[2], FF, args.in[1], scr, r, lane, RmGate{WGU1}); continue; } r -= I_GU;
            if (r < I_GU) { transpose_item(args.in[3], FF, args.in[1], scr, r, lane, RmUp{WGU1}); continue; } r -= I_GU;
            if (r < I_D) { transpose_item(args.in[4], DM, nullptr, scr, r, lane, RmLin{WD1, FF, 0}); continue; } r -= I_D;
            if (r < I_WIN) { transpose_item(args.in[6], INW, args.in[5], scr, r, lane, RmWin{WIN, WG}); continue; } r -= I_WIN;
            if (r < I_SQ) { transpose_item(args.in[11], DM, nullptr, scr, r, lane, RmLin{WPROJ, 2048, 0}); continue; } r -= I_SQ;
            if (r < I_SQ) { transpose_item(args.in[12], DM, nullptr, scr, r, lane, RmLin{WPROJ, 2048, 1024}); continue; } r -= I_SQ;
            if (r < I_SQ) { transpose_item(args.in[13], DM, nullptr, scr, r, lane, RmLin{WOUT, 1024, 0}); continue; } r -= I_SQ;
            if (r < I_GU) { transpose_item(args.in[15], FF, args.in[14], scr, r, lane, RmGate{WGU2}); continue; } r -= I_GU;
            if (r < I_GU) { transpose_item(args.in[16], FF, args.in[14], scr, r, lane, RmUp{WGU2}); continue; } r -= I_GU;
            transpose_item(args.in[17], DM, nullptr, scr, r, lane, RmLin{WD2, FF, 0});
        }
        { const int gt = vcu * (NWAVES * 64) + tid, NGT = G * NWAVES * 64;
          GAS v4u* z = (GAS v4u*)(WIN + (size_t)NZREAL * 1024);
          for (int i = gt; i < (NWIN - NZREAL) * 1024 * 2 / 16; i += NGT) z[i] = (v4u){0u, 0u, 0u, 0u};
          for (int i = gt; i < NWIN; i += NGT) BIN[i] = i < NZREAL ? args.in[7][i] : 0.f;
          for (int i = gt; i < 2048; i += NGT) BG[i] = args.in[7][NZREAL + i]; }
        for (int m = gw; m < M; m += NGW) {
            const GAS f32x4* xr = (const GAS f32x4*)(x + (size_t)m * DM) + lane;
            f32x4 v[4]; float s = 0.f;
#pragma unroll
            for (int j = 0; j < 4; ++j) { v[j] = xr[64 * j]; s += (v[j].x * v[j].x + v[j].y * v[j].y) + (v[j].z * v[j].z + v[j].w * v[j].w); }
            s = wave_sum(s);
            GAS v2u* o8 = (GAS v2u*)(XB + (size_t)m * DM) + lane;
#pragma unroll
            for (int j = 0; j < 4; ++j) o8[64 * j] = (v2u){pk2(v[j].x, v[j].y), pk2(v[j].z, v[j].w)};
            if (lane == 0) SSQ[m] = s;
        }
        SEAM(0);
    }
    if (IN(1)) {
        pg8::Gemm g{XB, XB, WGU1, 1024, 1024, 1024, 1 << 30}; pg8::StaticOrder S; S.init(M, NGU, G, bx);
        pg8::EpiSwiglu E{BIG, FF, SSQ};
        pg8::gemm_phase<pg8::EpiSwiglu, pg8::StaticOrder, true, true>(lds + RING_OFF, g, S, E);
        SEAM(1);
    }
    if (IN(2)) {
        pg8::Gemm g{BIG, BIG, WD1, FF, FF, FF, 1 << 30}; pg8::StaticOrder S; S.init(M, DM, G, bx);
        pg8::EpiRes E{x, args.out, XB, SSQ + M, 0.5f};
        pg8::gemm_phase<pg8::EpiRes, pg8::StaticOrder, true, true>(lds + RING_OFF, g, S, E);
        SEAM(2);
    }

    if (IN(3)) {
        pg8::Gemm g{XB, XB, WIN, 1024, 1024, 1024, 1 << 30}; pg8::StaticOrder S; S.init(M, NWIN, G, bx);
        pg8::EpiWin E{BIG, ZP, IFB, BIN, SSQ + M};
        pg8::gemm_phase<pg8::EpiWin, pg8::StaticOrder, true, true>(lds + RING_OFF, g, S, E);
        SEAM(3);
    }

    if (IN(4)) {
        for (int u = bx; u < BATCH * 4 * 32; u += G) att::attn_unit(BIG, args.in[8], u >> 7, (u >> 5) & 3, u & 31, lds + RING_OFF);
        for (int u = bx; u < 2048; u += G) ml::phaseA_unit(BIG, IFB, args.in[9], MG, NLB, SCB, u, lds + RING_OFF);
        SEAM(4);
    }
    if (IN(5)) {
        ml::scan_phase(MG, NLB, SCB, bx, G, tid);
        SEAM(5);
    }
    if (IN(6)) {
        for (int u = bx; u < 2048; u += G) ml::phaseC_unit(BIG, IFB, args.in[9], MG, NLB, SCB, args.in[10], u, lds + RING_OFF);
        SEAM(6);
    }
    if (IN(7)) {
        pg8::Gemm g{XB, XB, WG, 1024, 1024, 1024, 1 << 30}; pg8::StaticOrder S; S.init(M, 2048, G, bx);
        pg8::EpiGate E{BIG, ZP, 1536, 3584, BG, SSQ + M};
        pg8::gemm_phase<pg8::EpiGate, pg8::StaticOrder, true, true>(lds + RING_OFF, g, S, E);
        SEAM(7);
    }
    if (IN(8)) {
        pg8::Gemm g{BIG, BIG + 2560 - 1024, WPROJ, ZP, 2048, 2048, 16}; pg8::StaticOrder S; S.init(M, DM, G, bx);
        pg8::EpiProj E{BIG, ZP, 1536, 3584, MG};
        pg8::gemm_phase<pg8::EpiProj, pg8::StaticOrder, true, true>(lds + RING_OFF, g, S, E);
        SEAM(8);
    }
    if (IN(9)) {
        pg8::Gemm g{MG, MG, WOUT, 1024, 1024, 1024, 1 << 30}; pg8::StaticOrder S; S.init(M, DM, G, bx);
        pg8::EpiRes E{args.out, args.out, XB, SSQ + 2 * M, 1.0f};
        pg8::gemm_phase<pg8::EpiRes, pg8::StaticOrder, true, true>(lds + RING_OFF, g, S, E);
        SEAM(9);
    }
    if (IN(10)) {
        pg8::Gemm g{XB, XB, WGU2, 1024, 1024, 1024, 1 << 30}; pg8::StaticOrder S; S.init(M, NGU, G, bx);
        pg8::EpiSwiglu E{BIG, FF, SSQ + 2 * M};
        pg8::gemm_phase<pg8::EpiSwiglu, pg8::StaticOrder, true, true>(lds + RING_OFF, g, S, E);
        SEAM(10);
    }
    if (IN(11)) {
        pg8::Gemm g{BIG, BIG, WD2, FF, FF, FF, 1 << 30}; pg8::StaticOrder S; S.init(M, DM, G, bx);
        pg8::EpiRes E{args.out, args.out, nullptr, SSQ + 3 * M, 0.5f};
        pg8::gemm_phase<pg8::EpiRes, pg8::StaticOrder, true, true>(lds + RING_OFF, g, S, E);
        SEAM(11);
    }
    if (IN(12)) {
        const int gw = vcu * NWAVES + wave, NGW = G * NWAVES; const float* gf = args.in[18];
        for (int m = gw; m < M; m += NGW) {
            GAS f32x4* xr = (GAS f32x4*)(args.out + (size_t)m * DM) + lane;
            const float rs = pg8::rstd_of(SSQ[3 * M + m]);
#pragma unroll
            for (int j = 0; j < 4; ++j) { const f32x4 gv = *((const f32x4*)gf + lane + 64 * j); f32x4 v = xr[64 * j]; xr[64 * j] = v * rs * gv; }
        }
    }
#undef IN
#undef SEAM
}

extern "C" void kernel_launch(void* const* d_in, const int* in_sizes, int n_in, void* d_out, int out_size, void* d_ws, size_t ws_size, hipStream_t stream) {
    static int grid = 0;
    if (grid == 0) {
        int dev = 0, cus = 0, per_cu = 0;
        if (n_in != 19 || out_size != M * DM || ws_size < WS_END) { fprintf(stderr, "kernel_launch: unexpected problem shape (n_in %d out %d ws %zu)\n", n_in, out_size, ws_size); grid = -1; return; }
        if (hipGetDevice(&dev) != hipSuccess || hipDeviceGetAttribute(&cus, hipDeviceAttributeMultiprocessorCount, dev) != hipSuccess) { grid = -1; return; }
        if (hipFuncSetAttribute((const void*)mk_fwd, hipFuncAttributeMaxDynamicSharedMemorySize, LDS_BYTES) != hipSuccess) { fprintf(stderr, "kernel_launch: hipFuncSetAttribute failed\n"); grid = -1; return; }
        if (hipOccupancyMaxActiveBlocksPerMultiprocessor(&per_cu, (const void*)mk_fwd, NWAVES * 64, LDS_BYTES) != hipSuccess || per_cu < 1) { fprintf(stderr, "kernel_launch: occupancy query says %d blocks per CU\n", per_cu); grid = -1; return; }
        (void)hipGetLastError();
        grid = cus;
    }
    if (grid < 0) return;
    (void)hipMemsetAsync((char*)d_ws + WS_CTL, 0, CTL_ZERO_BYTES, stream);
    Args a{};
    for (int i = 0; i < 19; ++i) a.in[i] = (const float*)d_in[i];
    a.out = (float*)d_out; a.ws = (unsigned char*)d_ws; a.use_bar = 1; a.ph_lo = 0; a.ph_hi = 13;
    hipLaunchKernelGGL(mk_fwd, dim3(grid), dim3(NWAVES * 64), LDS_BYTES, stream, a);
}
```

Baseline: 1.215 ms.

## Batch mLSTM chunk units per block with register prefetch and LDS-cached conv weights

```diff
diff --git a/kernel.hip b/kernel.hip
--- a/kernel.hip
+++ b/kernel.hip
@@ -414,110 +414,6 @@
 struct RmWin  { bf16* Win; bf16* Wg; __device__ __forceinline__ bf16* operator()(int n) const { return n < NZREAL ? Win + (size_t)n * 1024 : Wg + (size_t)(n - NZREAL) * 1024; } };
 
 
-namespace nv {
-constexpr int S = 4096, AH = 16, AKV = 4, HD = 64, WIN_ = 128, MH = 8, CH = 64;
-constexpr float EPS = 1e-6f, CAP = 15.0f;
-__device__ __forceinline__ float sigmoidf_(float x) { return 1.0f / (1.0f + expf(-x)); }
-__device__ __forceinline__ float siluf_(float x) { return x / (1.0f + expf(-x)); }
-__device__ __forceinline__ float ld(const bf16* p) { return bf2f(*p); }
-__device__ __forceinline__ void st(bf16* p, float v) { *p = (bf16)f2bf(v); }
-__device__ __forceinline__ void attn_item(bf16* Z, const float* sinks, int w, int lane) {
-    const int r = w / AH, hq = w % AH, hk = hq / (AH / AKV), t = r % S, rb = r - t;
-    const float q = ld(Z + (size_t)r * ZP + hq * HD + lane);
-    float m = sinks[hq], l = 1.0f, acc = 0.f;
-    const int j0 = t - (WIN_ - 1) < 0 ? 0 : t - (WIN_ - 1);
-    for (int j = j0; j <= t; ++j) {
-        const float kv = ld(Z + (size_t)(rb + j) * ZP + 1024 + hk * HD + lane);
-        const float s = wave_sum(q * kv) * 0.125f;
-        const float mn = fmaxf(m, s), f = expf(m - mn), p = expf(s - mn);
-        l = l * f + p; acc = acc * f + p * ld(Z + (size_t)(rb + j) * ZP + 1280 + hk * HD + lane); m = mn;
-    }
-    st(Z + (size_t)r * ZP + hq * HD + lane, acc / l);
-}
-__device__ __forceinline__ void conv_item(const bf16* Z, const float* cw, bf16* qk, int idx) {
-    const int r = idx >> 10, c = idx & 1023, t = r % S;
-    float a = 0.f;
-#pragma unroll
-    for (int j = 0; j < 4; ++j) { const int tt = t - 3 + j; if (tt >= 0) a += ld(Z + (size_t)(r - 3 + j) * ZP + 1536 + c) * cw[j * 1024 + c]; }
-    a = siluf_(a); if (c >= 512) a *= 0.125f;
-    st(qk + (size_t)r * 1024 + c, a);
-}
-constexpr int MLSTM_LDS = (64 * 128 * 3 + 64 * 65 * 3 + 64 * 6 + 8 + 64) * 4;
-__device__ __forceinline__ void mlstm_seq(bf16* Z, const float* IF, const bf16* qk, const float* hnorm, int bh, LAS float* sm) {
-    LAS float* Cs = sm; LAS float* qs = Cs + 64 * 128; LAS float* ks = qs + 64 * 65; LAS float* vs = ks + 64 * 65; LAS float* Ss = vs + 64 * 128; LAS float* ns = Ss + 64 * 65;
-    LAS float* ig = ns + 64; LAS float* cum = ig + 64; LAS float* mt = cum + 64; LAS float* wint = mt + 64; LAS float* wk = wint + 64; LAS float* hs = wk + 64; LAS float* sc = hs + 64 * 128; LAS float* den = sc + 8;
-    const int h = bh % MH, b = bh / MH, tid = threadIdx.x;
-    for (int i = tid; i < 64 * 128; i += 512) Cs[i] = 0.f;
-    if (tid < 64) ns[tid] = 0.f;
-    if (tid == 0) sc[0] = 0.f;
-    __syncthreads();
-    for (int c = 0; c < S / CH; ++c) {
-        const size_t r0 = (size_t)b * S + c * CH;
-        for (int i = tid; i < 64 * 64; i += 512) { const int t = i >> 6, d = i & 63; qs[t * 65 + d] = ld(qk + (r0 + t) * 1024 + h * 64 + d); ks[t * 65 + d] = ld(qk + (r0 + t) * 1024 + 512 + h * 64 + d); }
-        for (int i = tid; i < 64 * 128; i += 512) { const int t = i >> 7, v = i & 127; vs[i] = ld(Z + (r0 + t) * ZP + 2560 + h * 128 + v); }
-        if (tid < 64) {
-            const float ip = IF[(r0 + tid) * 16 + h], fp = IF[(r0 + tid) * 16 + 8 + h];
-            ig[tid] = CAP * tanhf(ip / CAP);
-            const float fc = CAP * tanhf(fp / CAP);
-            cum[tid] = fc >= 0.f ? -log1pf(expf(-fc)) : fc - log1pf(expf(fc));
-        }
-        __syncthreads();
-        if (tid == 0) { float a = 0.f; for (int t = 0; t < 64; ++t) { a += cum[t]; cum[t] = a; } }
-        __syncthreads();
-        const float m_prev = sc[0];
-        if (tid < 64) {
-            float mx = -INFINITY;
-            for (int s = 0; s <= tid; ++s) mx = fmaxf(mx, cum[tid] - cum[s] + ig[s]);
-            const float li = cum[tid] + m_prev, m = fmaxf(li, mx);
-            mt[tid] = m; wint[tid] = expf(li - m);
-        }
-        if (tid == 64) {
-            const float total = cum[63]; float mx = -INFINITY;
-            for (int s = 0; s < 64; ++s) mx = fmaxf(mx, total - cum[s] + ig[s]);
-            const float mn = fmaxf(total + m_prev, mx);
-            sc[1] = mn; sc[2] = expf(total + m_prev - mn);
-        }
-        __syncthreads();
-        if (tid < 64) wk[tid] = expf(cum[63] - cum[tid] + ig[tid] - sc[1]);
-        for (int i = tid; i < 64 * 64; i += 512) {
-            const int t = i >> 6, s = i & 63; float v = 0.f;
-            if (s <= t) { float d = 0.f; for (int k = 0; k < 64; ++k) d = fmaf(qs[t * 65 + k], ks[s * 65 + k], d); v = d * expf(cum[t] - cum[s] + ig[s] - mt[t]); }
-            Ss[t * 65 + s] = v;
-        }
-        __syncthreads();
-        if (tid < 64) { float d = 0.f; for (int s = 0; s < 64; ++s) d += Ss[tid * 65 + s]; float qn = 0.f; for (int k = 0; k < 64; ++k) qn = fmaf(qs[tid * 65 + k], ns[k], qn);
-            d += wint[tid] * qn; den[tid] = fmaxf(fabsf(d), expf(-mt[tid])); }
-        __syncthreads();
-        for (int i = tid; i < 64 * 128; i += 512) {
-            const int t = i >> 7, v = i & 127; float a = 0.f, bq = 0.f;
-            for (int s = 0; s <= t; ++s) a = fmaf(Ss[t * 65 + s], vs[s * 128 + v], a);
-            for (int k = 0; k < 64; ++k) bq = fmaf(qs[t * 65 + k], Cs[k * 128 + v], bq);
-            hs[i] = (a + wint[t] * bq) / den[t];
-        }
-        __syncthreads();
-        for (int i = tid; i < 64 * 128; i += 512) {
-            const int d = i >> 7, v = i & 127; float a = 0.f;
-            for (int s = 0; s < 64; ++s) a = fmaf(wk[s] * ks[s * 65 + d], vs[s * 128 + v], a);
-            Cs[i] = sc[2] * Cs[i] + a;
-        }
-        if (tid < 64) { float a = 0.f; for (int s = 0; s < 64; ++s) a = fmaf(wk[s], ks[s * 65 + tid], a); ns[tid] = sc[2] * ns[tid] + a; }
-        {
-            const int wv = tid >> 6, lane = tid & 63;
-            for (int t = wv; t < 64; t += 8) {
-                const float a = hs[t * 128 + lane], bb = hs[t * 128 + 64 + lane];
-                const float rr = rsqrtf(wave_sum(a * a + bb * bb) * (1.0f / 128.0f) + EPS);
-                bf16* zr = Z + (r0 + t) * ZP;
-                st(zr + 2560 + h * 128 + lane, sigmoidf_(ld(zr + 3584 + h * 128 + lane)) * a * rr * hnorm[h * 128 + lane]);
-                st(zr + 2560 + h * 128 + 64 + lane, sigmoidf_(ld(zr + 3584 + h * 128 + 64 + lane)) * bb * rr * hnorm[h * 128 + 64 + lane]);
-            }
-        }
-        __syncthreads();
-        if (tid == 0) sc[0] = sc[1];
-        __syncthreads();
-    }
-}
-}
-
 namespace att {
 typedef float f32x16 __attribute__((ext_vector_type(16)));
 typedef short s16x4 __attribute__((ext_vector_type(4)));
@@ -527,7 +423,8 @@
 __device__ __forceinline__ unsigned pk_bf16(float lo, float hi) { return pg8::cvt_pk_bf16(lo, hi); }
 
 __device__ __forceinline__ void attn_unit(bf16* Z, const float* sinks, int b, int hkv, int qb, LAS unsigned char* lds) {
-    const int tid = threadIdx.x, lane = tid & 63, wave = __builtin_amdgcn_readfirstlane(tid >> 6), c = lane & 31, hi = lane >> 5;
+    int tid_ = threadIdx.x; asm volatile("" : "+v"(tid_));
+    const int tid = tid_, lane = tid & 63, wave = __builtin_amdgcn_readfirstlane(tid >> 6), c = lane & 31, hi = lane >> 5;
     const int q0 = qb * 128; const size_t rowbase = (size_t)b * SEQ;
 #pragma unroll
     for (int i = 0; i < 4; ++i) {
@@ -627,14 +524,14 @@
 using att::f32x16; using att::s16x4; using att::tr_read; using att::pk_bf16;
 constexpr int QSTR = 144, KWSTR = 192, VSTR = 320, CSTR = 144, HSTR = 528;
 constexpr float LOG2E = 1.4426950408889634f;
-__device__ __forceinline__ float logsig(float x) { return x >= 0.f ? -log1pf(expf(-x)) : x - log1pf(expf(x)); }
 __device__ __forceinline__ float fexp(float x) { return __builtin_amdgcn_exp2f(x * LOG2E); }
 __device__ __forceinline__ float bflo(unsigned w) { return __builtin_bit_cast(float, w << 16); }
 __device__ __forceinline__ float bfhi(unsigned w) { return __builtin_bit_cast(float, w & 0xffff0000u); }
-__device__ __forceinline__ void gates(const float* IF, size_t r0, int h, int lane, float& cum, float& g, float& pm) {
-    const float zi = IF[(r0 + lane) * 16 + h], zf = IF[(r0 + lane) * 16 + 8 + h];
-    const float ig = 15.0f * tanhf(zi * (1.0f / 15.0f)), fc = 15.0f * tanhf(zf * (1.0f / 15.0f));
-    float cs = logsig(fc);
+__device__ __forceinline__ void gates(float zi, float zf, int lane, float& cum, float& g, float& pm) {
+    const float ig = 15.0f - 30.0f * __builtin_amdgcn_rcpf(1.0f + __builtin_amdgcn_exp2f(zi * (2.0f / 15.0f * LOG2E)));
+    const float fc = 15.0f - 30.0f * __builtin_amdgcn_rcpf(1.0f + __builtin_amdgcn_exp2f(zf * (2.0f / 15.0f * LOG2E)));
+    const float lf = fminf(fc, 0.f) - 0.6931471805599453f * __builtin_amdgcn_logf(1.0f + __builtin_amdgcn_exp2f(-fabsf(fc) * LOG2E));
+    float cs = lf;
 #pragma unroll
     for (int o = 1; o < 64; o <<= 1) { const float t = __shfl_up(cs, o); if (lane >= o) cs += t; }
     cum = cs; g = ig - cs; float p = g;
@@ -642,181 +539,236 @@
     for (int o = 1; o < 64; o <<= 1) { const float t = __shfl_up(p, o); if (lane >= o) p = fmaxf(p, t); }
     pm = p;
 }
-__device__ __forceinline__ void conv8(const bf16* Z, size_t row, int tpos, int col, const float* cw, int cwc, float (&o)[8]) {
+__device__ __forceinline__ void load_cwt(LAS float* cwt, const float* cw, int h, int tid) {
+    const int j = tid >> 6, d = tid & 63;
+    cwt[j * 64 + d] = cw[(j & 3) * 1024 + (j >> 2) * 512 + h * 64 + d];
+}
+__device__ __forceinline__ void conv8(const v4u (&x)[4], float m0, float m1, float m2, LAS const float* w, int ch8, float (&o)[8]) {
     float a[8];
 #pragma unroll
     for (int e = 0; e < 8; ++e) a[e] = 0.f;
 #pragma unroll
     for (int j = 0; j < 4; ++j) {
-        if (tpos - 3 + j >= 0) {
-            const v4u x = *(const v4u*)(Z + (row - 3 + j) * ZP + col);
-            const f32x4 w0 = *(const f32x4*)(cw + j * 1024 + cwc), w1 = *(const f32x4*)(cw + j * 1024 + cwc + 4);
-            a[0] += bflo(x.x) * w0[0]; a[1] += bfhi(x.x) * w0[1]; a[2] += bflo(x.y) * w0[2]; a[3] += bfhi(x.y) * w0[3];
-            a[4] += bflo(x.z) * w1[0]; a[5] += bfhi(x.z) * w1[1]; a[6] += bflo(x.w) * w1[2]; a[7] += bfhi(x.w) * w1[3];
-        }
+        const float mk = j == 0 ? m0 : (j == 1 ? m1 : (j == 2 ? m2 : 1.0f));
+        const f32x4 w0 = *(LAS const f32x4*)(w + j * 64 + ch8 * 8) * mk, w1 = *(LAS const f32x4*)(w + j * 64 + ch8 * 8 + 4) * mk;
+        a[0] += bflo(x[j].x) * w0[0]; a[1] += bfhi(x[j].x) * w0[1]; a[2] += bflo(x[j].y) * w0[2]; a[3] += bfhi(x[j].y) * w0[3];
+        a[4] += bflo(x[j].z) * w1[0]; a[5] += bfhi(x[j].z) * w1[1]; a[6] += bflo(x[j].w) * w1[2]; a[7] += bfhi(x[j].w) * w1[3];
     }
 #pragma unroll
     for (int e = 0; e < 8; ++e) o[e] = a[e] * pg8::fast_sigmoid(a[e]);
 }
 __device__ __forceinline__ v4u pack8(const float (&o)[8]) { v4u w; w.x = pk_bf16(o[0], o[1]); w.y = pk_bf16(o[2], o[3]); w.z = pk_bf16(o[4], o[5]); w.w = pk_bf16(o[6], o[7]); return w; }
-
-constexpr int A_KW = 0, A_V = 64 * KWSTR, A_END = A_V + 64 * VSTR;
-__device__ __forceinline__ void phaseA_unit(const bf16* Z, const float* IF, const float* cw, bf16* CT, float* NL, float* SCAL, int u, LAS unsigned char* lds) {
-    const int tid = threadIdx.x, lane = tid & 63, wave = __builtin_amdgcn_readfirstlane(tid >> 6), c = lane & 31, hi = lane >> 5;
+__device__ __forceinline__ int unit_of(int bx, int i) { return (bx >> 3) * 64 + (bx & 7) + 8 * i; }
+
+constexpr int A_KW = 0, A_V = 64 * KWSTR, A_CWT = A_V + 64 * VSTR, A_END = A_CWT + 2048;
+struct ALoad { v4u k[4]; v4u v[2]; float gi, gf; };
+__device__ __forceinline__ void phaseA_issue(ALoad& L, const bf16* Z, const float* IF, int u, int tid, int lane) {
     const int h = (u >> 6) & 7, b = u >> 9, cc = u & 63; const size_t r0 = (size_t)b * SEQ + cc * 64;
-    float cum, g, pm; gates(IF, r0, h, lane, cum, g, pm);
-    const float P = __shfl(pm, 63), total = __shfl(cum, 63);
-    const float wkv = fexp(g - P);
-    if (tid == 0) { SCAL[u * 4] = total; SCAL[u * 4 + 1] = P; }
-    {
-        const int t = tid >> 3, ch8 = tid & 7; const float wk_t = __shfl(wkv, wave * 8 + (lane >> 3)) * 0.125f;
-        float kf[8]; conv8(Z, r0 + t, cc * 64 + t, 2048 + h * 64 + ch8 * 8, cw, 512 + h * 64 + ch8 * 8, kf);
-#pragma unroll
-        for (int e = 0; e < 8; ++e) kf[e] *= wk_t;
-        *(LAS v4u*)(lds + A_KW + t * KWSTR + ch8 * 16) = pack8(kf);
-    }
-#pragma unroll
-    for (int i = 0; i < 2; ++i) { const int idx = tid + 512 * i, tt = idx >> 4, chv = idx & 15;
-        *(LAS v4u*)(lds + A_V + tt * VSTR + chv * 16) = *(const v4u*)(Z + (r0 + tt) * ZP + 2560 + h * 128 + chv * 8); }
+    const int t = tid >> 3, ch8 = tid & 7;
+#pragma unroll
+    for (int j = 0; j < 4; ++j) { const int dt = (cc * 64 + t - 3 + j) < 0 ? 0 : (t - 3 + j); L.k[j] = *(const v4u*)(Z + (r0 + dt) * ZP + 2048 + h * 64 + ch8 * 8); }
+#pragma unroll
+    for (int i = 0; i < 2; ++i) { const int idx = tid + 512 * i, tt = idx >> 4, chv = idx & 15; L.v[i] = *(const v4u*)(Z + (r0 + tt) * ZP + 2560 + h * 128 + chv * 8); }
+    L.gi = IF[(r0 + lane) * 16 + h]; L.gf = IF[(r0 + lane) * 16 + 8 + h];
+}
+__device__ __forceinline__ void phaseA_all(const bf16* Z, const float* IF, const float* cw, bf16* CT, float* NL, float* SCAL, int bx, LAS unsigned char* lds) {
+    int tid_ = threadIdx.x; asm volatile("" : "+v"(tid_));
+    const int tid = tid_, lane = tid & 63, wave = __builtin_amdgcn_readfirstlane(tid >> 6), c = lane & 31, hi = lane >> 5;
+    const int h = (bx >> 3) & 7;
+    load_cwt((LAS float*)(lds + A_CWT), cw, h, tid);
+    ALoad L; phaseA_issue(L, Z, IF, unit_of(bx, 0), tid, lane);
     __syncthreads();
-    const int db = wave >> 2, vb = wave & 3, g16 = (lane >> 4) & 1, q4 = (lane & 15) >> 2, p4 = lane & 3;
-    f32x16 acc = {};
-    LAS const unsigned char* ka = lds + A_KW + (8 * hi + q4) * KWSTR + (32 * db + 16 * g16 + 4 * p4) * 2;
-    LAS const unsigned char* va = lds + A_V + (8 * hi + q4) * VSTR + (32 * vb + 16 * g16 + 4 * p4) * 2;
-#pragma unroll
-    for (int ks = 0; ks < 4; ++ks) {
-        const s16x4 a0 = tr_read(ka + (16 * ks) * KWSTR), a1 = tr_read(ka + (16 * ks + 4) * KWSTR);
-        const s16x4 b0 = tr_read(va + (16 * ks) * VSTR), b1 = tr_read(va + (16 * ks + 4) * VSTR);
-        acc = __builtin_amdgcn_mfma_f32_32x32x16_bf16((bf16x8){a0[0], a0[1], a0[2], a0[3], a1[0], a1[1], a1[2], a1[3]}, (bf16x8){b0[0], b0[1], b0[2], b0[3], b1[0], b1[1], b1[2], b1[3]}, acc, 0, 0, 0);
-    }
-    bf16* crow = CT + ((size_t)u * 128 + 32 * vb + c) * 64 + 32 * db + 4 * hi;
-#pragma unroll
-    for (int gq = 0; gq < 4; ++gq) { v2u w; w.x = pk_bf16(acc[4 * gq], acc[4 * gq + 1]); w.y = pk_bf16(acc[4 * gq + 2], acc[4 * gq + 3]); *(v2u*)(crow + 8 * gq) = w; }
-    if (tid < 64) { float s = 0.f;
+#pragma unroll 1
+    for (int i = 0; i < 8; ++i) {
+        const int u = unit_of(bx, i), cc = u & 63;
+        float cum, g, pm; gates(L.gi, L.gf, lane, cum, g, pm);
+        const float P = __shfl(pm, 63), total = __shfl(cum, 63);
+        const float wkv = fexp(g - P);
+        if (tid == 0) { SCAL[u * 4] = total; SCAL[u * 4 + 1] = P; }
+        {   const int t = tid >> 3, ch8 = tid & 7; const float wk_t = __shfl(wkv, wave * 8 + (lane >> 3)) * 0.125f;
+            const int tp = cc * 64 + t; float kf[8];
+            conv8(L.k, tp - 3 >= 0 ? 1.f : 0.f, tp - 2 >= 0 ? 1.f : 0.f, tp - 1 >= 0 ? 1.f : 0.f, (LAS const float*)(lds + A_CWT) + 256, ch8, kf);
+#pragma unroll
+            for (int e = 0; e < 8; ++e) kf[e] *= wk_t;
+            *(LAS v4u*)(lds + A_KW + t * KWSTR + ch8 * 16) = pack8(kf);
+        }
+#pragma unroll
+        for (int q = 0; q < 2; ++q) { const int idx = tid + 512 * q, tt = idx >> 4, chv = idx & 15; *(LAS v4u*)(lds + A_V + tt * VSTR + chv * 16) = L.v[q]; }
+        __syncthreads();
+        if (i + 1 < 8) phaseA_issue(L, Z, IF, unit_of(bx, i + 1), tid, lane);
+        const int db = wave >> 2, vb = wave & 3, g16 = (lane >> 4) & 1, q4 = (lane & 15) >> 2, p4 = lane & 3;
+        f32x16 acc = {};
+        LAS const unsigned char* ka = lds + A_KW + (8 * hi + q4) * KWSTR + (32 * db + 16 * g16 + 4 * p4) * 2;
+        LAS const unsigned char* va = lds + A_V + (8 * hi + q4) * VSTR + (32 * vb + 16 * g16 + 4 * p4) * 2;
+#pragma unroll
+        for (int ks = 0; ks < 4; ++ks) {
+            const s16x4 a0 = tr_read(ka + (16 * ks) * KWSTR), a1 = tr_read(ka + (16 * ks + 4) * KWSTR);
+            const s16x4 b0 = tr_read(va + (16 * ks) * VSTR), b1 = tr_read(va + (16 * ks + 4) * VSTR);
+            acc = __builtin_amdgcn_mfma_f32_32x32x16_bf16((bf16x8){a0[0], a0[1], a0[2], a0[3], a1[0], a1[1], a1[2], a1[3]}, (bf16x8){b0[0], b0[1], b0[2], b0[3], b1[0], b1[1], b1[2], b1[3]}, acc, 0, 0, 0);
+        }
+        bf16* crow = CT + ((size_t)u * 128 + 32 * vb + c) * 64 + 32 * db + 4 * hi;
+#pragma unroll
+        for (int gq = 0; gq < 4; ++gq) { v2u w; w.x = pk_bf16(acc[4 * gq], acc[4 * gq + 1]); w.y = pk_bf16(acc[4 * gq + 2], acc[4 * gq + 3]); *(v2u*)(crow + 8 * gq) = w; }
+        if (tid < 64) { float s = 0.f;
 #pragma unroll 8
-        for (int sidx = 0; sidx < 64; ++sidx) s += bf2f(*(LAS const unsigned short*)(lds + A_KW + sidx * KWSTR + tid * 2));
-        NL[u * 64 + tid] = s; }
-    __syncthreads();
-}
-
-__device__ __forceinline__ void scan_phase(bf16* CT, float* NL, float* SCAL, int bx, int G, int tid) {
-    for (int gid = bx * 512 + tid; gid < 32 * 4096; gid += G * 512) {
-        const int bh = gid >> 12, e2 = gid & 4095, u0 = bh * 64;
-        unsigned* p = (unsigned*)CT + (size_t)u0 * 4096 + e2;
-        float s0 = 0.f, s1 = 0.f, sn = 0.f, m = 0.f;
+            for (int sidx = 0; sidx < 64; ++sidx) s += bf2f(*(LAS const unsigned short*)(lds + A_KW + sidx * KWSTR + tid * 2));
+            NL[u * 64 + tid] = s; }
+        __syncthreads();
+    }
+}
+
+__device__ __forceinline__ void scan_phase(bf16* CT, float* NL, float* SCAL, int bx, int tid_in) {
+    int tid = tid_in; asm volatile("" : "+v"(tid));
+    const int bh = bx >> 3, sub = bx & 7, u0 = bh * 64;
+    if (tid < 128) {
+        v4u* p = (v4u*)CT + (size_t)u0 * 1024 + sub * 128 + tid;
+        float s[8]; float m = 0.f;
+#pragma unroll
+        for (int e = 0; e < 8; ++e) s[e] = 0.f;
 #pragma unroll 8
         for (int cidx = 0; cidx < 64; ++cidx) {
-            const unsigned w = p[(size_t)cidx * 4096];
+            const v4u w = p[(size_t)cidx * 1024];
             const float tot = SCAL[(u0 + cidx) * 4], P = SCAL[(u0 + cidx) * 4 + 1];
             const float Mx = fmaxf(m, P), dec = fexp(m - Mx), ee = fexp(P - Mx);
-            p[(size_t)cidx * 4096] = pk_bf16(s0, s1);
-            s0 = dec * s0 + ee * bflo(w); s1 = dec * s1 + ee * bfhi(w);
-            if (e2 < 64) { float* np = NL + (u0 + cidx) * 64 + e2; const float nl = *np; *np = sn; sn = dec * sn + ee * nl; }
-            if (e2 == 0) SCAL[(u0 + cidx) * 4 + 2] = m;
+            v4u o; o.x = pk_bf16(s[0], s[1]); o.y = pk_bf16(s[2], s[3]); o.z = pk_bf16(s[4], s[5]); o.w = pk_bf16(s[6], s[7]);
+            p[(size_t)cidx * 1024] = o;
+            s[0] = dec * s[0] + ee * bflo(w.x); s[1] = dec * s[1] + ee * bfhi(w.x); s[2] = dec * s[2] + ee * bflo(w.y); s[3] = dec * s[3] + ee * bfhi(w.y);
+            s[4] = dec * s[4] + ee * bflo(w.z); s[5] = dec * s[5] + ee * bfhi(w.z); s[6] = dec * s[6] + ee * bflo(w.w); s[7] = dec * s[7] + ee * bfhi(w.w);
             m = tot + Mx;
         }
-    }
-}
-
-constexpr int C_Q = 0, C_K = C_Q + 64 * QSTR, C_V = C_K + 64 * QSTR, C_C = C_V + 64 * VSTR, C_H = C_C + 128 * CSTR, C_G = C_H + 64 * HSTR, C_N = C_G + 256, C_RED = C_N + 256, C_END = C_RED + 1024;
-__device__ __forceinline__ void phaseC_unit(bf16* Z, const float* IF, const float* cw, const bf16* CT, const float* NL, const float* SCAL, const float* gn, int u, LAS unsigned char* lds) {
-    const int tid = threadIdx.x, lane = tid & 63, wave = __builtin_amdgcn_readfirstlane(tid >> 6), c = lane & 31, hi = lane >> 5;
+    } else if (sub == 0 && tid < 192) {
+        const int d = tid - 128; float sn = 0.f, m = 0.f;
+#pragma unroll 8
+        for (int cidx = 0; cidx < 64; ++cidx) {
+            const float tot = SCAL[(u0 + cidx) * 4], P = SCAL[(u0 + cidx) * 4 + 1];
+            const float Mx = fmaxf(m, P), dec = fexp(m - Mx), ee = fexp(P - Mx);
+            float* np = NL + (u0 + cidx) * 64 + d; const float nl = *np; *np = sn; sn = dec * sn + ee * nl;
+            if (d == 0) SCAL[(u0 + cidx) * 4 + 2] = m;
+            m = tot + Mx;
+        }
+    }
+}
+
+constexpr int C_Q = 0, C_K = C_Q + 64 * QSTR, C_V = C_K + 64 * QSTR, C_C = C_V + 64 * VSTR, C_H = C_C + 128 * CSTR, C_G = C_H + 64 * HSTR, C_N = C_G + 256, C_RED = C_N + 256, C_CWT = C_RED + 1024, C_GN = C_CWT + 2048, C_END = C_GN + 512;
+struct CLoad { v4u q[4], k[4], v[2], ct[2]; float gi, gf, np, mprev; };
+__device__ __forceinline__ void phaseC_issue(CLoad& L, const bf16* Z, const float* IF, const bf16* CT, const float* NL, const float* SCAL, int u, int tid, int lane) {
     const int h = (u >> 6) & 7, b = u >> 9, cc = u & 63; const size_t r0 = (size_t)b * SEQ + cc * 64;
-    float cum, g, pm; gates(IF, r0, h, lane, cum, g, pm);
-    const float m_prev = SCAL[u * 4 + 2];
-    const float Mt = fmaxf(m_prev, pm), wint = fexp(m_prev - Mt), flo = fexp(-(cum + Mt));
-    if (wave == 0) *(LAS float*)(lds + C_G + lane * 4) = g;
-    {
-        const int t = tid >> 3, ch8 = tid & 7; float f[8];
-        conv8(Z, r0 + t, cc * 64 + t, 1536 + h * 64 + ch8 * 8, cw, h * 64 + ch8 * 8, f);
-        *(LAS v4u*)(lds + C_Q + t * QSTR + ch8 * 16) = pack8(f);
-        conv8(Z, r0 + t, cc * 64 + t, 2048 + h * 64 + ch8 * 8, cw, 512 + h * 64 + ch8 * 8, f);
-#pragma unroll
-        for (int e = 0; e < 8; ++e) f[e] *= 0.125f;
-        *(LAS v4u*)(lds + C_K + t * QSTR + ch8 * 16) = pack8(f);
-    }
-#pragma unroll
-    for (int i = 0; i < 2; ++i) { const int idx = tid + 512 * i, tt = idx >> 4, chv = idx & 15;
-        *(LAS v4u*)(lds + C_V + tt * VSTR + chv * 16) = *(const v4u*)(Z + (r0 + tt) * ZP + 2560 + h * 128 + chv * 8); }
-#pragma unroll
-    for (int i = 0; i < 2; ++i) { const int idx = tid + 512 * i, vv = idx >> 3, ch = idx & 7;
-        *(LAS v4u*)(lds + C_C + vv * CSTR + ch * 16) = *(const v4u*)(CT + ((size_t)u * 128 + vv) * 64 + ch * 8); }
-    if (tid < 64) *(LAS float*)(lds + C_N + tid * 4) = NL[u * 64 + tid];
+    const int t = tid >> 3, ch8 = tid & 7;
+#pragma unroll
+    for (int j = 0; j < 4; ++j) { const int dt = (cc * 64 + t - 3 + j) < 0 ? 0 : (t - 3 + j); const bf16* zr = Z + (r0 + dt) * ZP + h * 64 + ch8 * 8; L.q[j] = *(const v4u*)(zr + 1536); L.k[j] = *(const v4u*)(zr + 2048); }
+#pragma unroll
+    for (int i = 0; i < 2; ++i) { const int idx = tid + 512 * i, tt = idx >> 4, chv = idx & 15; L.v[i] = *(const v4u*)(Z + (r0 + tt) * ZP + 2560 + h * 128 + chv * 8); }
+#pragma unroll
+    for (int i = 0; i < 2; ++i) { const int idx = tid + 512 * i, vv = idx >> 3, ch = idx & 7; L.ct[i] = *(const v4u*)(CT + ((size_t)u * 128 + vv) * 64 + ch * 8); }
+    L.gi = IF[(r0 + lane) * 16 + h]; L.gf = IF[(r0 + lane) * 16 + 8 + h];
+    L.np = NL[u * 64 + lane]; L.mprev = SCAL[u * 4 + 2];
+}
+__device__ __forceinline__ void phaseC_all(bf16* Z, const float* IF, const float* cw, const bf16* CT, const float* NL, const float* SCAL, const float* gn, int bx, LAS unsigned char* lds) {
+    int tid_ = threadIdx.x; asm volatile("" : "+v"(tid_));
+    const int tid = tid_, lane = tid & 63, wave = __builtin_amdgcn_readfirstlane(tid >> 6), c = lane & 31, hi = lane >> 5;
+    const int h = (bx >> 3) & 7;
+    load_cwt((LAS float*)(lds + C_CWT), cw, h, tid);
+    if (tid < 128) *(LAS float*)(lds + C_GN + tid * 4) = gn[h * 128 + tid];
+    CLoad L; phaseC_issue(L, Z, IF, CT, NL, SCAL, unit_of(bx, 0), tid, lane);
     __syncthreads();
-    const int tb = wave >> 2, vb = wave & 3, g16 = (lane >> 4) & 1, q4 = (lane & 15) >> 2, p4 = lane & 3;
-    const float Mt_c = __shfl(Mt, 32 * tb + c), wint_c = __shfl(wint, 32 * tb + c), flo_c = __shfl(flo, 32 * tb + c);
-    bf16x8 qf[4];
-#pragma unroll
-    for (int ks = 0; ks < 4; ++ks) qf[ks] = *(LAS const bf16x8*)(lds + C_Q + (32 * tb + c) * QSTR + (16 * ks + 8 * hi) * 2);
-    f32x16 X[2]; float dsum = 0.f;
-#pragma unroll
-    for (int j = 0; j < 2; ++j) {
-        X[j] = (f32x16){};
-        if (j <= tb) {
-            LAS const unsigned char* kb = lds + C_K + (32 * j + c) * QSTR + hi * 16;
-#pragma unroll
-            for (int ks = 0; ks < 4; ++ks) X[j] = __builtin_amdgcn_mfma_f32_32x32x16_bf16(*(LAS const bf16x8*)(kb + ks * 32), qf[ks], X[j], 0, 0, 0);
-#pragma unroll
-            for (int r = 0; r < 16; ++r) {
-                const int s = 32 * j + (r & 3) + 8 * (r >> 2) + 4 * hi;
-                const float gs = *(LAS const float*)(lds + C_G + s * 4);
-                const float w = (s <= 32 * tb + c) ? fexp(gs - Mt_c) : 0.f;
-                X[j][r] *= w; dsum += X[j][r];
+#pragma unroll 1
+    for (int i = 0; i < 8; ++i) {
+        const int u = unit_of(bx, i), b = u >> 9, cc = u & 63; const size_t r0 = (size_t)b * SEQ + cc * 64;
+        float cum, g, pm; gates(L.gi, L.gf, lane, cum, g, pm);
+        const float m_prev = L.mprev;
+        const float Mt = fmaxf(m_prev, pm), wint = fexp(m_prev - Mt), flo = fexp(-(cum + Mt));
+        if (wave == 0) { *(LAS float*)(lds + C_G + lane * 4) = g; *(LAS float*)(lds + C_N + lane * 4) = L.np; }
+        {   const int t = tid >> 3, ch8 = tid & 7, tp = cc * 64 + t; float f[8];
+            const float m0 = tp - 3 >= 0 ? 1.f : 0.f, m1 = tp - 2 >= 0 ? 1.f : 0.f, m2 = tp - 1 >= 0 ? 1.f : 0.f;
+            conv8(L.q, m0, m1, m2, (LAS const float*)(lds + C_CWT), ch8, f);
+            *(LAS v4u*)(lds + C_Q + t * QSTR + ch8 * 16) = pack8(f);
+            conv8(L.k, m0, m1, m2, (LAS const float*)(lds + C_CWT) + 256, ch8, f);
+#pragma unroll
+            for (int e = 0; e < 8; ++e) f[e] *= 0.125f;
+            *(LAS v4u*)(lds + C_K + t * QSTR + ch8 * 16) = pack8(f);
+        }
+#pragma unroll
+        for (int q = 0; q < 2; ++q) { const int idx = tid + 512 * q, tt = idx >> 4, chv = idx & 15; *(LAS v4u*)(lds + C_V + tt * VSTR + chv * 16) = L.v[q]; }
+#pragma unroll
+        for (int q = 0; q < 2; ++q) { const int idx = tid + 512 * q, vv = idx >> 3, ch = idx & 7; *(LAS v4u*)(lds + C_C + vv * CSTR + ch * 16) = L.ct[q]; }
+        __syncthreads();
+        v4u og[2];
+#pragma unroll
+        for (int q = 0; q < 2; ++q) { const int idx = tid + 512 * q; og[q] = *(const v4u*)(Z + (r0 + (idx >> 4)) * ZP + 3584 + h * 128 + (idx & 15) * 8); }
+        if (i + 1 < 8) phaseC_issue(L, Z, IF, CT, NL, SCAL, unit_of(bx, i + 1), tid, lane);
+        const int tb = wave >> 2, vb = wave & 3, g16 = (lane >> 4) & 1, q4 = (lane & 15) >> 2, p4 = lane & 3;
+        const float Mt_c = __shfl(Mt, 32 * tb + c), wint_c = __shfl(wint, 32 * tb + c), flo_c = __shfl(flo, 32 * tb + c);
+        bf16x8 qf[4];
+#pragma unroll
+        for (int ks = 0; ks < 4; ++ks) qf[ks] = *(LAS const bf16x8*)(lds + C_Q + (32 * tb + c) * QSTR + (16 * ks + 8 * hi) * 2);
+        f32x16 X[2]; float dsum = 0.f;
+#pragma unroll
+        for (int j = 0; j < 2; ++j) {
+            X[j] = (f32x16){};
+            if (j <= tb) {
+                LAS const unsigned char* kb = lds + C_K + (32 * j + c) * QSTR + hi * 16;
+#pragma unroll
+                for (int ks = 0; ks < 4; ++ks) X[j] = __builtin_amdgcn_mfma_f32_32x32x16_bf16(*(LAS const bf16x8*)(kb + ks * 32), qf[ks], X[j], 0, 0, 0);
+#pragma unroll
+                for (int r = 0; r < 16; ++r) {
+                    const int s = 32 * j + (r & 3) + 8 * (r >> 2) + 4 * hi;
+                    const float gs = *(LAS const float*)(lds + C_G + s * 4);
+                    const float w = (s <= 32 * tb + c) ? fexp(gs - Mt_c) : 0.f;
+                    X[j][r] *= w; dsum += X[j][r];
+                }
             }
         }
-    }
-    dsum += __shfl_xor(dsum, 32);
-    float qn = 0.f;
-    {   LAS const unsigned char* qr = lds + C_Q + (32 * tb + c) * QSTR + hi * 64; LAS const float* nr = (LAS const float*)(lds + C_N) + 32 * hi;
-#pragma unroll
-        for (int k4 = 0; k4 < 4; ++k4) { const v4u x = *(LAS const v4u*)(qr + k4 * 16);
-            qn += bflo(x.x) * nr[8 * k4] + bfhi(x.x) * nr[8 * k4 + 1] + bflo(x.y) * nr[8 * k4 + 2] + bfhi(x.y) * nr[8 * k4 + 3] + bflo(x.z) * nr[8 * k4 + 4] + bfhi(x.z) * nr[8 * k4 + 5] + bflo(x.w) * nr[8 * k4 + 6] + bfhi(x.w) * nr[8 * k4 + 7]; }
-    }
-    qn += __shfl_xor(qn, 32);
-    const float den = dsum + wint_c * qn, inv = __builtin_amdgcn_rcpf(fmaxf(fabsf(den), flo_c));
-    f32x16 acc = {};
-#pragma unroll
-    for (int ks = 0; ks < 4; ++ks) acc = __builtin_amdgcn_mfma_f32_32x32x16_bf16(*(LAS const bf16x8*)(lds + C_C + (32 * vb + c) * CSTR + (16 * ks + 8 * hi) * 2), qf[ks], acc, 0, 0, 0);
-#pragma unroll
-    for (int r = 0; r < 16; ++r) acc[r] *= wint_c;
-    LAS const unsigned char* va = lds + C_V + (4 * hi + q4) * VSTR + (32 * vb + 16 * g16 + 4 * p4) * 2;
-#pragma unroll
-    for (int j = 0; j < 2; ++j) {
-        if (j <= tb) {
-#pragma unroll
-            for (int s2 = 0; s2 < 2; ++s2) {
-                const s16x4 a0 = tr_read(va + (32 * j + 16 * s2) * VSTR), a1 = tr_read(va + (32 * j + 16 * s2 + 8) * VSTR);
-                v4u w; w.x = pk_bf16(X[j][8 * s2], X[j][8 * s2 + 1]); w.y = pk_bf16(X[j][8 * s2 + 2], X[j][8 * s2 + 3]); w.z = pk_bf16(X[j][8 * s2 + 4], X[j][8 * s2 + 5]); w.w = pk_bf16(X[j][8 * s2 + 6], X[j][8 * s2 + 7]);
-                acc = __builtin_amdgcn_mfma_f32_32x32x16_bf16((bf16x8){a0[0], a0[1], a0[2], a0[3], a1[0], a1[1], a1[2], a1[3]}, __builtin_bit_cast(bf16x8, w), acc, 0, 0, 0);
+        dsum += __shfl_xor(dsum, 32);
+        float qn = 0.f;
+        {   LAS const unsigned char* qr = lds + C_Q + (32 * tb + c) * QSTR + hi * 64; LAS const float* nr = (LAS const float*)(lds + C_N) + 32 * hi;
+#pragma unroll
+            for (int k4 = 0; k4 < 4; ++k4) { const v4u x = *(LAS const v4u*)(qr + k4 * 16);
+                qn += bflo(x.x) * nr[8 * k4] + bfhi(x.x) * nr[8 * k4 + 1] + bflo(x.y) * nr[8 * k4 + 2] + bfhi(x.y) * nr[8 * k4 + 3] + bflo(x.z) * nr[8 * k4 + 4] + bfhi(x.z) * nr[8 * k4 + 5] + bflo(x.w) * nr[8 * k4 + 6] + bfhi(x.w) * nr[8 * k4 + 7]; }
+        }
+        qn += __shfl_xor(qn, 32);
+        const float den = dsum + wint_c * qn, inv = __builtin_amdgcn_rcpf(fmaxf(fabsf(den), flo_c));
+        f32x16 acc = {};
+#pragma unroll
+        for (int ks = 0; ks < 4; ++ks) acc = __builtin_amdgcn_mfma_f32_32x32x16_bf16(*(LAS const bf16x8*)(lds + C_C + (32 * vb + c) * CSTR + (16 * ks + 8 * hi) * 2), qf[ks], acc, 0, 0, 0);
+#pragma unroll
+        for (int r = 0; r < 16; ++r) acc[r] *= wint_c;
+        LAS const unsigned char* va = lds + C_V + (4 * hi + q4) * VSTR + (32 * vb + 16 * g16 + 4 * p4) * 2;
+#pragma unroll
+        for (int j = 0; j < 2; ++j) {
+            if (j <= tb) {
+#pragma unroll
+                for (int s2 = 0; s2 < 2; ++s2) {
+                    const s16x4 a0 = tr_read(va + (32 * j + 16 * s2) * VSTR), a1 = tr_read(va + (32 * j + 16 * s2 + 8) * VSTR);
+                    v4u w; w.x = pk_bf16(X[j][8 * s2], X[j][8 * s2 + 1]); w.y = pk_bf16(X[j][8 * s2 + 2], X[j][8 * s2 + 3]); w.z = pk_bf16(X[j][8 * s2 + 4], X[j][8 * s2 + 5]); w.w = pk_bf16(X[j][8 * s2 + 6], X[j][8 * s2 + 7]);
+                    acc = __builtin_amdgcn_mfma_f32_32x32x16_bf16((bf16x8){a0[0], a0[1], a0[2], a0[3], a1[0], a1[1], a1[2], a1[3]}, __builtin_bit_cast(bf16x8, w), acc, 0, 0, 0);
+                }
             }
         }
-    }
-    float ss = 0.f;
-#pragma unroll
-    for (int r = 0; r < 16; ++r) { acc[r] *= inv; ss += acc[r] * acc[r]; }
-    ss += __shfl_xor(ss, 32);
-    if (hi == 0) *(LAS float*)(lds + C_RED + (vb * 64 + 32 * tb + c) * 4) = ss;
-#pragma unroll
-    for (int gq = 0; gq < 4; ++gq) *(LAS f32x4*)(lds + C_H + (32 * tb + c) * HSTR + (32 * vb + 8 * gq + 4 * hi) * 4) = (f32x4){acc[4 * gq], acc[4 * gq + 1], acc[4 * gq + 2], acc[4 * gq + 3]};
-    __syncthreads();
-#pragma unroll
-    for (int i = 0; i < 2; ++i) {
-        const int idx = tid + 512 * i, t = idx >> 4, ch = idx & 15;
-        LAS const float* red = (LAS const float*)(lds + C_RED);
-        const float tot = (red[t] + red[64 + t]) + (red[128 + t] + red[192 + t]);
-        const float rs = __builtin_amdgcn_rsqf(tot * (1.0f / 128.0f) + 1e-6f);
-        const f32x4 h0 = *(LAS const f32x4*)(lds + C_H + t * HSTR + ch * 32), h1 = *(LAS const f32x4*)(lds + C_H + t * HSTR + ch * 32 + 16);
-        bf16* zr = Z + (r0 + t) * ZP + h * 128 + ch * 8;
-        const v4u o = *(const v4u*)(zr + 3584);
-        const f32x4 g0 = *(const f32x4*)(gn + h * 128 + ch * 8), g1 = *(const f32x4*)(gn + h * 128 + ch * 8 + 4);
-        float f[8];
-        f[0] = pg8::fast_sigmoid(bflo(o.x)) * h0[0] * rs * g0[0]; f[1] = pg8::fast_sigmoid(bfhi(o.x)) * h0[1] * rs * g0[1];
-        f[2] = pg8::fast_sigmoid(bflo(o.y)) * h0[2] * rs * g0[2]; f[3] = pg8::fast_sigmoid(bfhi(o.y)) * h0[3] * rs * g0[3];
-        f[4] = pg8::fast_sigmoid(bflo(o.z)) * h1[0] * rs * g1[0]; f[5] = pg8::fast_sigmoid(bfhi(o.z)) * h1[1] * rs * g1[1];
-        f[6] = pg8::fast_sigmoid(bflo(o.w)) * h1[2] * rs * g1[2]; f[7] = pg8::fast_sigmoid(bfhi(o.w)) * h1[3] * rs * g1[3];
-        *(v4u*)(zr + 2560) = pack8(f);
-    }
-    __syncthreads();
+        float ss = 0.f;
+#pragma unroll
+        for (int r = 0; r < 16; ++r) { acc[r] *= inv; ss += acc[r] * acc[r]; }
+        ss += __shfl_xor(ss, 32);
+        if (hi == 0) *(LAS float*)(lds + C_RED + (vb * 64 + 32 * tb + c) * 4) = ss;
+#pragma unroll
+        for (int gq = 0; gq < 4; ++gq) *(LAS f32x4*)(lds + C_H + (32 * tb + c) * HSTR + (32 * vb + 8 * gq + 4 * hi) * 4) = (f32x4){acc[4 * gq], acc[4 * gq + 1], acc[4 * gq + 2], acc[4 * gq + 3]};
+        __syncthreads();
+#pragma unroll
+        for (int q = 0; q < 2; ++q) {
+            const int idx = tid + 512 * q, t = idx >> 4, ch = idx & 15; const v4u o = og[q];
+            const f32x4 gn0 = *(LAS const f32x4*)(lds + C_GN + ch * 32), gn1 = *(LAS const f32x4*)(lds + C_GN + ch * 32 + 16);
+            LAS const float* red = (LAS const float*)(lds + C_RED);
+            const float tot = (red[t] + red[64 + t]) + (red[128 + t] + red[192 + t]);
+            const float rs = __builtin_amdgcn_rsqf(tot * (1.0f / 128.0f) + 1e-6f);
+            const f32x4 h0 = *(LAS const f32x4*)(lds + C_H + t * HSTR + ch * 32), h1 = *(LAS const f32x4*)(lds + C_H + t * HSTR + ch * 32 + 16);
+            float f[8];
+            f[0] = pg8::fast_sigmoid(bflo(o.x)) * h0[0] * rs * gn0[0]; f[1] = pg8::fast_sigmoid(bfhi(o.x)) * h0[1] * rs * gn0[1];
+            f[2] = pg8::fast_sigmoid(bflo(o.y)) * h0[2] * rs * gn0[2]; f[3] = pg8::fast_sigmoid(bfhi(o.y)) * h0[3] * rs * gn0[3];
+            f[4] = pg8::fast_sigmoid(bflo(o.z)) * h1[0] * rs * gn1[0]; f[5] = pg8::fast_sigmoid(bfhi(o.z)) * h1[1] * rs * gn1[1];
+            f[6] = pg8::fast_sigmoid(bflo(o.w)) * h1[2] * rs * gn1[2]; f[7] = pg8::fast_sigmoid(bfhi(o.w)) * h1[3] * rs * gn1[3];
+            *(v4u*)(Z + (r0 + t) * ZP + 2560 + h * 128 + ch * 8) = pack8(f);
+        }
+        __syncthreads();
+    }
 }
 }
 
@@ -904,15 +856,15 @@
 
     if (IN(4)) {
         for (int u = bx; u < BATCH * 4 * 32; u += G) att::attn_unit(BIG, args.in[8], u >> 7, (u >> 5) & 3, u & 31, lds + RING_OFF);
-        for (int u = bx; u < 2048; u += G) ml::phaseA_unit(BIG, IFB, args.in[9], MG, NLB, SCB, u, lds + RING_OFF);
+        for (int v = bx; v < 256; v += G) ml::phaseA_all(BIG, IFB, args.in[9], MG, NLB, SCB, v, lds + RING_OFF);
         SEAM(4);
     }
     if (IN(5)) {
-        ml::scan_phase(MG, NLB, SCB, bx, G, tid);
+        for (int v = bx; v < 256; v += G) ml::scan_phase(MG, NLB, SCB, v, tid);
         SEAM(5);
     }
     if (IN(6)) {
-        for (int u = bx; u < 2048; u += G) ml::phaseC_unit(BIG, IFB, args.in[9], MG, NLB, SCB, args.in[10], u, lds + RING_OFF);
+        for (int v = bx; v < 256; v += G) ml::phaseC_all(BIG, IFB, args.in[9], MG, NLB, SCB, args.in[10], v, lds + RING_OFF);
         SEAM(6);
     }
     if (IN(7)) {
```

New measurement: 1.161 ms. -4.4%, faster.
